# Kernel optimization log

Hardware: AMD Instinct MI355X
Metric: run time of the kernel (lower is better)

## Reference

```python
"""Hybrid bidirectional encoder block (parallel gated token mixers + SwiGLU channel mixer).

Inputs:  x   (BATCH, SEQ, D_MODEL) float32 residual stream
         mem (BATCH, N_MEM, D_MODEL) float32 fixed memory tokens
         per-layer weights carry a leading DEPTH axis; rel_bias (REL_BUCKETS, A_HEADS) is shared by all layers.
Output:  (BATCH, SEQ, D_MODEL)

Per layer:
  h = RMSNorm(x); one combined projection of h -> [q/k/v of mixer A | q/k/v of mixer B | q of mixer C | 3 branch gates]
  A: LongNet mixture of dilated bidirectional sliding windows, (128,1),(512,4),(2048,16), QK-norm, T5 relative bias,
     groups combined per position weighted by their softmax denominators
  B: grouped-query attention, QK-norm, 2-D axial rotary (row = t // GRID_W, col = t % GRID_W), 128-query blocks
  C: cross-attention (4 heads) into RMSNorm(mem), QK-norm
  each branch -> D_MODEL, merged by per-channel sigmoid gates from h, one output projection, residual add
  then pre-RMSNorm SwiGLU FFN with residual add.
"""
import math
import jax, jax.numpy as jnp
from jax import lax
import numpy as np

D_MODEL = 2048
BATCH = 4
SEQ = 4096
DEPTH = 1

HEAD_DIM = 128
N_MEM = 256
GRID_W = 64
DIL_PAIRS = ((128, 1), (512, 4), (2048, 16))
A_HEADS_PER_GROUP = 2
A_HEADS = A_HEADS_PER_GROUP * len(DIL_PAIRS)
A_BLOCK = 64
B_Q_HEADS = 6
B_KV_HEADS = 2
B_QBLOCK = 128
ROPE_THETA = 10000.0
C_HEADS = 4
N_BRANCH = 3
REL_BUCKETS = 32
REL_MAX_DIST = 1024
D_FF = -(-8 * D_MODEL // (3 * 256)) * 256
EPS = 1e-6
NEG = -1e30

A_W = A_HEADS * HEAD_DIM
A_OUT_W = A_HEADS_PER_GROUP * HEAD_DIM
B_QW = B_Q_HEADS * HEAD_DIM
B_KVW = B_KV_HEADS * HEAD_DIM
C_W = C_HEADS * HEAD_DIM
IN_SPLITS = (A_W, A_W, A_W, B_QW, B_KVW, B_KVW, C_W, N_BRANCH * D_MODEL)
IN_W = sum(IN_SPLITS)


def rms_norm(x, g):
    xf = x.astype(jnp.float32)
    y = xf * lax.rsqrt(jnp.mean(xf * xf, axis=-1, keepdims=True) + EPS)
    return (y * g.astype(jnp.float32)).astype(x.dtype)


def split_heads(t, h):
    return t.reshape(t.shape[0], t.shape[1], h, HEAD_DIM)


def t5_bucket(rel):
    """Bidirectional T5 bucket of rel = key_pos - query_pos (int32)."""
    nb = REL_BUCKETS // 2
    ret = jnp.where(rel > 0, nb, 0)
    n = jnp.abs(rel)
    max_exact = nb // 2
    large = max_exact + (jnp.log(jnp.maximum(n, 1).astype(jnp.float32) / max_exact)
                         / math.log(REL_MAX_DIST / max_exact) * (nb - max_exact)).astype(jnp.int32)
    large = jnp.minimum(large, nb - 1)
    return ret + jnp.where(n < max_exact, n, large)


def dilated_group(q, k, v, bias_tab, window, dil):
    """q,k,v: (B,S,h,D). Each query t attends keys t + j*dil, |j| <= window/(2*dil).
    Keys are gathered by stride via a residue-class reshape, then banded blocks.
    Returns normalised output (B,S,h,D) f32 and log-denominator lse (B,S,h) f32."""
    b, s, h, dh = q.shape
    L = s // dil
    radius = window // (2 * dil)
    n = b * dil

    def to_res(t):
        return t.reshape(b, L, dil, h, dh).transpose(0, 2, 1, 3, 4).reshape(n, L, h, dh)

    qr, kr, vr = to_res(q), to_res(k), to_res(v)
    nb = -(-L // A_BLOCK)
    lp = nb * A_BLOCK
    side = -(-radius // A_BLOCK)
    pad = side * A_BLOCK
    wk = (2 * side + 1) * A_BLOCK
    qb = jnp.pad(qr, ((0, 0), (0, lp - L), (0, 0), (0, 0))).reshape(n, nb, A_BLOCK, h, dh)

    def band(t):
        tp = jnp.pad(t, ((0, 0), (pad, lp - L + pad), (0, 0), (0, 0))).reshape(n, nb + 2 * side, A_BLOCK, h, dh)
        return jnp.concatenate([tp[:, i:i + nb] for i in range(2 * side + 1)], axis=2)

    kb, vb = band(kr), band(vr)
    rel = (jnp.arange(wk) - pad)[None, :] - jnp.arange(A_BLOCK)[:, None]
    bias = bias_tab[t5_bucket(rel * dil)].transpose(2, 0, 1).astype(jnp.float32)
    k_pos = jnp.arange(nb)[:, None] * A_BLOCK - pad + jnp.arange(wk)[None, :]
    valid = (jnp.abs(rel) <= radius)[None] & ((k_pos >= 0) & (k_pos < L))[:, None, :]
    sc = jnp.einsum('nbqhd,nbkhd->nbhqk', qb, kb, preferred_element_type=jnp.float32) / math.sqrt(dh)
    sc = jnp.where(valid[None, :, None], sc + bias[None, None], NEG)
    m = jnp.max(sc, axis=-1, keepdims=True)
    p = jnp.exp(sc - m)
    l = jnp.sum(p, axis=-1, keepdims=True)
    o = jnp.einsum('nbhqk,nbkhd->nbqhd', p, vb.astype(jnp.float32))
    o = o / l[..., 0].transpose(0, 1, 3, 2)[..., None]
    lse = (m + jnp.log(l))[..., 0].transpose(0, 1, 3, 2)
    o = o.reshape(n, lp, h, dh)[:, :L]
    lse = lse.reshape(n, lp, h)[:, :L]
    o = o.reshape(b, dil, L, h, dh).transpose(0, 2, 1, 3, 4).reshape(b, s, h, dh)
    lse = lse.reshape(b, dil, L, h).transpose(0, 2, 1, 3).reshape(b, s, h)
    return o, lse


def axial_rope_tables(s):
    rows = s // GRID_W
    r = jnp.repeat(jnp.arange(rows), GRID_W).astype(jnp.float32)
    c = jnp.tile(jnp.arange(GRID_W), rows).astype(jnp.float32)
    nf = HEAD_DIM // 4
    inv = ROPE_THETA ** (-jnp.arange(nf, dtype=jnp.float32) / nf)
    ang = jnp.concatenate([r[:, None] * inv, c[:, None] * inv], axis=-1)
    return jnp.cos(ang), jnp.sin(ang)


def apply_rope(x, cos, sin):
    b, s, h, dh = x.shape
    xf = x.astype(jnp.float32).reshape(b, s, h, dh // 2, 2)
    x0, x1 = xf[..., 0], xf[..., 1]
    c, sn = cos[None, :, None, :], sin[None, :, None, :]
    out = jnp.stack([x0 * c - x1 * sn, x0 * sn + x1 * c], axis=-1)
    return out.reshape(b, s, h, dh).astype(x.dtype)


def gqa_blocks(q, k, v):
    """q (B,S,Hq,D), k/v (B,S,Hkv,D); dense bidirectional attention swept in query blocks."""
    b, s, hq, dh = q.shape
    g = hq // B_KV_HEADS
    nblk = s // B_QBLOCK
    qb = q.reshape(b, nblk, B_QBLOCK, B_KV_HEADS, g, dh).transpose(1, 0, 2, 3, 4, 5)

    def one_block(qq):
        sc = jnp.einsum('bqkgd,bskd->bkgqs', qq, k, preferred_element_type=jnp.float32) / math.sqrt(dh)
        p = jax.nn.softmax(sc, axis=-1)
        return jnp.einsum('bkgqs,bskd->bqkgd', p, v.astype(jnp.float32)).astype(q.dtype)

    o = lax.map(one_block, qb)
    return o.transpose(1, 0, 2, 3, 4, 5).reshape(b, s, hq * dh)


def setup_inputs(seed: int = 0) -> dict:
    key = jax.random.key(seed)
    ks = jax.random.split(key, 24)
    f32 = jnp.float32

    def w(k, shape, fan_in):
        return jax.random.normal(k, shape, f32) * (fan_in ** -0.5)

    def gain(k, shape):
        return 1.0 + 0.05 * jax.random.normal(k, shape, f32)

    Dp = DEPTH
    return {
        "x": jax.random.normal(ks[0], (BATCH, SEQ, D_MODEL), f32),
        "mem": jax.random.normal(ks[1], (BATCH, N_MEM, D_MODEL), f32),
        "rel_bias": 0.5 * jax.random.normal(ks[2], (REL_BUCKETS, A_HEADS), f32),
        "g_mix": gain(ks[3], (Dp, D_MODEL)),
        "w_in": w(ks[4], (Dp, D_MODEL, IN_W), D_MODEL),
        "g_qa": gain(ks[5], (Dp, HEAD_DIM)),
        "g_ka": gain(ks[6], (Dp, HEAD_DIM)),
        "g_qb": gain(ks[7], (Dp, HEAD_DIM)),
        "g_kb": gain(ks[8], (Dp, HEAD_DIM)),
        "g_mem": gain(ks[9], (Dp, D_MODEL)),
        "w_mem_kv": w(ks[10], (Dp, D_MODEL, 2 * C_W), D_MODEL),
        "g_qc": gain(ks[11], (Dp, HEAD_DIM)),
        "g_kc": gain(ks[12], (Dp, HEAD_DIM)),
        "w_br_a": w(ks[13], (Dp, A_OUT_W, D_MODEL), A_OUT_W),
        "w_br_b": w(ks[14], (Dp, B_QW, D_MODEL), B_QW),
        "w_br_c": w(ks[15], (Dp, C_W, D_MODEL), C_W),
        "w_o": w(ks[16], (Dp, D_MODEL, D_MODEL), D_MODEL),
        "g_ffn": gain(ks[17], (Dp, D_MODEL)),
        "w_ffn_in": w(ks[18], (Dp, D_MODEL, 2 * D_FF), D_MODEL),
        "w_ffn_out": w(ks[19], (Dp, D_FF, D_MODEL), D_FF),
    }


def reference(x, mem, rel_bias, g_mix, w_in, g_qa, g_ka, g_qb, g_kb, g_mem, w_mem_kv,
              g_qc, g_kc, w_br_a, w_br_b, w_br_c, w_o, g_ffn, w_ffn_in, w_ffn_out):
    b, s, _ = x.shape
    cos, sin = axial_rope_tables(s)
    offs = np.cumsum((0,) + IN_SPLITS)
    for layer in range(DEPTH):
        h = rms_norm(x, g_mix[layer])
        proj = h @ w_in[layer]
        qa, ka, va, qb, kb, vb, qc, gt = [proj[..., offs[i]:offs[i + 1]] for i in range(len(IN_SPLITS))]

        qa = rms_norm(split_heads(qa, A_HEADS), g_qa[layer])
        ka = rms_norm(split_heads(ka, A_HEADS), g_ka[layer])
        va = split_heads(va, A_HEADS)
        outs, lses = [], []
        for gi, (win, dil) in enumerate(DIL_PAIRS):
            sl = slice(gi * A_HEADS_PER_GROUP, (gi + 1) * A_HEADS_PER_GROUP)
            o, lse = dilated_group(qa[:, :, sl], ka[:, :, sl], va[:, :, sl], rel_bias[:, sl], win, dil)
            outs.append(o)
            lses.append(lse)
        wgt = jax.nn.softmax(jnp.stack(lses), axis=0)
        oa = jnp.sum(wgt[..., None] * jnp.stack(outs), axis=0).reshape(b, s, A_OUT_W).astype(x.dtype)

        qb = apply_rope(rms_norm(split_heads(qb, B_Q_HEADS), g_qb[layer]), cos, sin)
        kb = apply_rope(rms_norm(split_heads(kb, B_KV_HEADS), g_kb[layer]), cos, sin)
        ob = gqa_blocks(qb, kb, split_heads(vb, B_KV_HEADS))

        mkv = rms_norm(mem, g_mem[layer]) @ w_mem_kv[layer]
        kc = rms_norm(split_heads(mkv[..., :C_W], C_HEADS), g_kc[layer])
        vc = split_heads(mkv[..., C_W:], C_HEADS)
        qc = rms_norm(split_heads(qc, C_HEADS), g_qc[layer])
        sc = jnp.einsum('bqhd,bmhd->bhqm', qc, kc, preferred_element_type=jnp.float32) / math.sqrt(HEAD_DIM)
        pc = jax.nn.softmax(sc, axis=-1)
        oc = jnp.einsum('bhqm,bmhd->bqhd', pc, vc.astype(jnp.float32)).reshape(b, s, C_W).astype(x.dtype)

        gates = jax.nn.sigmoid(gt.astype(jnp.float32)).reshape(b, s, N_BRANCH, D_MODEL)
        merged = (gates[:, :, 0] * (oa @ w_br_a[layer]).astype(jnp.float32)
                  + gates[:, :, 1] * (ob @ w_br_b[layer]).astype(jnp.float32)
                  + gates[:, :, 2] * (oc @ w_br_c[layer]).astype(jnp.float32)).astype(x.dtype)
        x = x + merged @ w_o[layer]

        hf = rms_norm(x, g_ffn[layer]) @ w_ffn_in[layer]
        x = x + (jax.nn.silu(hf[..., :D_FF]) * hf[..., D_FF:]) @ w_ffn_out[layer]
    return x
```

## Files before the change

kernel.hip:

```cpp
#include <hip/hip_runtime.h>
#include <cstdio>
#include <cstdint>

#ifndef MK_N_LAUNCHES
#define MK_N_LAUNCHES 1
#endif

#ifndef WGM_BIG
#define WGM_BIG 2
#endif
#ifndef WGM_SMALL
#define WGM_SMALL 2
#endif
#ifndef PROBE_DUP
#define PROBE_DUP -1
#endif
#define LAS __attribute__((address_space(3)))
#define GAS __attribute__((address_space(1)))
typedef unsigned short bf16_t;
typedef short bf16x8 __attribute__((ext_vector_type(8)));
typedef float f32x4 __attribute__((ext_vector_type(4)));
typedef float f32x2 __attribute__((ext_vector_type(2)));
typedef float f32x16 __attribute__((ext_vector_type(16)));
typedef unsigned u32x4 __attribute__((ext_vector_type(4)));
typedef unsigned u32x2 __attribute__((ext_vector_type(2)));
typedef __bf16 bf16x2_t __attribute__((ext_vector_type(2)));

constexpr int NB = 4, SEQ = 4096, DM = 2048, T = NB * SEQ, HD = 128, NMEM = 256, TM = NB * NMEM;
constexpr int INW = 10240, QKVW = 4096, GATEW = 6144, DFF = 5632;
constexpr int OALLW = 1536, O_A = 0, O_B = 256, O_C = 1024;
constexpr int C_QA = 0, C_KA = 768, C_VA = 1536, C_QB = 2304, C_KB = 3072, C_VB = 3328, C_QC = 3584;
constexpr float EPS = 1e-6f;
constexpr float LOG2E = 1.4426950408889634f;
constexpr float QSCALE = 0.08838834764831845f * LOG2E;

constexpr size_t MiB = 1u << 20;
constexpr size_t WS_CTL = 0, CTL_ZERO_BYTES = 1 * MiB;
constexpr size_t WS_SSQ = 512 * 1024;
constexpr size_t WS_ROPE = 1 * MiB;
constexpr size_t WS_BIAS = 1 * MiB + 65536;
constexpr size_t WS_LSE = 2 * MiB;
constexpr size_t WS_WIN = 4 * MiB;
constexpr size_t WS_WMKV = 44 * MiB;
constexpr size_t WS_WBR = 48 * MiB;
constexpr size_t WS_WO = 54 * MiB;
constexpr size_t WS_WFO = 62 * MiB;
constexpr size_t WS_WFI = 452 * MiB;
constexpr size_t WS_QKV = 84 * MiB;
constexpr size_t WS_GATES = 212 * MiB;
constexpr size_t WS_OALL = 404 * MiB;
constexpr size_t WS_END = 496 * MiB;
constexpr size_t DO_HB = 0;
constexpr size_t DO_OG = 64 * MiB;
constexpr size_t DO_MEMN = 88 * MiB;
constexpr size_t DO_MKV = 92 * MiB;
constexpr int CW_BAR = 4096;

__device__ __forceinline__ unsigned cvtpk(float lo, float hi) { f32x2 v = {lo, hi}; bf16x2_t b = __builtin_convertvector(v, bf16x2_t); return __builtin_bit_cast(unsigned, b); }
__device__ __forceinline__ float bf_lo(unsigned w) { return __builtin_bit_cast(float, w << 16); }
__device__ __forceinline__ float bf_hi(unsigned w) { return __builtin_bit_cast(float, w & 0xffff0000u); }
__device__ __forceinline__ float bf2f(bf16_t h) { return __builtin_bit_cast(float, (unsigned)h << 16); }
__device__ __forceinline__ float wave_sum(float v) {
#pragma unroll
    for (int o = 1; o < 64; o <<= 1) v += __shfl_xor(v, o);
    return v;
}
#define LDS_WAIT() asm volatile("s_waitcnt lgkmcnt(0)" ::: "memory")
#define VM_WAIT() asm volatile("s_waitcnt vmcnt(0)" ::: "memory")

struct Args { const float* in[20]; float* out; unsigned char* ws; int ph_lo, ph_hi; };
struct Frame {
    LAS unsigned char* lds;
    const __attribute__((address_space(4))) Args* a;
    GAS unsigned char* ws; GAS float* out;
    int tid, lane, wave, vcu, G;
};
#define F_x         ((const float*)(const GAS float*)F.a->in[0])
#define F_mem       ((const float*)(const GAS float*)F.a->in[1])
#define F_rel_bias  ((const float*)(const GAS float*)F.a->in[2])
#define F_g_mix     ((const float*)(const GAS float*)F.a->in[3])
#define F_w_in      ((const float*)(const GAS float*)F.a->in[4])
#define F_g_qa      ((const float*)(const GAS float*)F.a->in[5])
#define F_g_ka      ((const float*)(const GAS float*)F.a->in[6])
#define F_g_qb      ((const float*)(const GAS float*)F.a->in[7])
#define F_g_kb      ((const float*)(const GAS float*)F.a->in[8])
#define F_g_mem     ((const float*)(const GAS float*)F.a->in[9])
#define F_w_mem_kv  ((const float*)(const GAS float*)F.a->in[10])
#define F_g_qc      ((const float*)(const GAS float*)F.a->in[11])
#define F_g_kc      ((const float*)(const GAS float*)F.a->in[12])
#define F_w_br_a    ((const float*)(const GAS float*)F.a->in[13])
#define F_w_br_b    ((const float*)(const GAS float*)F.a->in[14])
#define F_w_br_c    ((const float*)(const GAS float*)F.a->in[15])
#define F_w_o       ((const float*)(const GAS float*)F.a->in[16])
#define F_g_ffn     ((const float*)(const GAS float*)F.a->in[17])
#define F_w_ffn_in  ((const float*)(const GAS float*)F.a->in[18])
#define F_w_ffn_out ((const float*)(const GAS float*)F.a->in[19])
#define F_ctl   ((unsigned*)(GAS unsigned*)(F.ws + WS_CTL))
#define F_ssq   ((float*)(GAS float*)(F.ws + WS_SSQ))
#define F_rope  ((f32x2*)(GAS f32x2*)(F.ws + WS_ROPE))
#define F_biasT ((float*)(GAS float*)(F.ws + WS_BIAS))
#define F_lse   ((float*)(GAS float*)(F.ws + WS_LSE))
#define F_Win   ((bf16_t*)(GAS bf16_t*)(F.ws + WS_WIN))
#define F_Wmkv  ((bf16_t*)(GAS bf16_t*)(F.ws + WS_WMKV))
#define F_Wbr   ((bf16_t*)(GAS bf16_t*)(F.ws + WS_WBR))
#define F_Wo    ((bf16_t*)(GAS bf16_t*)(F.ws + WS_WO))
#define F_Wfo   ((bf16_t*)(GAS bf16_t*)(F.ws + WS_WFO))
#define F_Wfi   ((bf16_t*)(GAS bf16_t*)(F.ws + WS_WFI))
#define F_QKV   ((bf16_t*)(GAS bf16_t*)(F.ws + WS_QKV))
#define F_GATES ((bf16_t*)(GAS bf16_t*)(F.ws + WS_GATES))
#define F_OALL  ((bf16_t*)(GAS bf16_t*)(F.ws + WS_OALL))
#define F_OG    ((bf16_t*)(GAS bf16_t*)((GAS unsigned char*)F.out + DO_OG))
#define F_HB1   ((bf16_t*)(GAS bf16_t*)((GAS unsigned char*)F.out + DO_HB))
#define F_HB2   F_HB1
#define HB_SPLIT 16384
#define F_MEMN  ((bf16_t*)(GAS bf16_t*)((GAS unsigned char*)F.out + DO_MEMN))
#define F_MKV   ((bf16_t*)(GAS bf16_t*)((GAS unsigned char*)F.out + DO_MKV))
#define F_X1B   ((bf16_t*)(GAS bf16_t*)(F.ws + WS_QKV))
#define F_ACT   ((bf16_t*)(GAS bf16_t*)(F.ws + WS_GATES))
#define F_out   ((float*)F.out)

namespace pg8 {
constexpr int BM = 256, BK = 64, HALF = 128, HTB = HALF * BK * 2, STAGE_BYTES = 8 * HTB, NXCD = 8;
__host__ __device__ __forceinline__ int lds_byte(int r, int c) { const int st = (r >> 4) * 2 + (c >> 5), rr = r & 15, cc = c & 31, ob = rr * 64 + cc * 2; return st * 1024 + (ob ^ (((ob >> 9) & 1) << 5)); }
__host__ __device__ __forceinline__ void stage_rc(int b, int& R, int& C) { const int st = b / 1024, sb = b % 1024, swz = sb ^ (((sb >> 9) & 1) << 5); R = (st >> 1) * 16 + swz / 64; C = (st & 1) * 32 + (swz % 64) / 2; }
__host__ __device__ __forceinline__ int perm32(int rho) { const int n = rho >> 4, i = rho & 15; return 8 * (i >> 2) + 4 * n + (i & 3); }

struct Unit { int pm, pn, br; };
struct Gemm { const bf16_t* A; const bf16_t* Bt; int lda, ldb, M, N, K; const bf16_t* A2; int pm_split; int nbr; };
struct StaticOrder {
    int nM, nN, nwg, G, c, WGM, nbr;
    __device__ void init(int M, int N, int G_, int c_, int wgm_) { nM = M / BM; nN = N / BM; nwg = nM * nN; G = G_; c = c_; WGM = wgm_; nbr = 1; }
    __device__ bool next(int i, Unit& u) const {
        const int ti = (nbr == 3) ? i / 3 : i; u.br = i - ti * nbr;
        const long L = (long)ti * G + c; if (L >= nwg) return false;
        int wgid = (int)L; { const int q = nwg / NXCD, r = nwg % NXCD, xcd = wgid % NXCD, off = wgid / NXCD; wgid = (xcd < r ? xcd * (q + 1) : r * (q + 1) + (xcd - r) * q) + off; }
        const int nig = WGM * nN, gid = wgid / nig, fm = gid * WGM, gsz = (nM - fm) < WGM ? (nM - fm) : WGM;
        u.pm = fm + ((wgid % nig) % gsz); u.pn = (wgid % nig) / gsz; return true;
    }
};

template <class Epi>
__device__ __forceinline__ void gemm_phase(LAS unsigned char* lds, const Gemm g, const StaticOrder& S, const Epi& E, const int tid) {
    const int wid = __builtin_amdgcn_readfirstlane(tid >> 6), lane = tid & 63, wr = wid >> 2, wc = wid & 3, fr = lane & 15, fq = lane >> 4;
    const int K = g.K;
#define PG8_K0(u_) ((g.nbr == 3) ? ((u_).br == 0 ? 0 : ((u_).br == 1 ? 4 : 16)) : 0)
#define PG8_NT(u_) ((g.nbr == 3) ? ((u_).br == 0 ? 4 : ((u_).br == 1 ? 12 : 8)) : K / BK)
    unsigned voffA, voffB;
    { int R, C; stage_rc(tid * 16, R, C); const int Rb = (R & ~31) + perm32(R & 31); voffA = (unsigned)(R * g.lda + C) * 2u; voffB = (unsigned)(Rb * g.ldb + C) * 2u; }
    const size_t rstep_voffA = (size_t)64 * g.lda * 2, rstep_voffB = (size_t)64 * g.ldb * 2;
    const size_t kstep = (size_t)(BK * 2);
    const size_t hstepA = (size_t)HALF * g.lda * 2, hstepB = (size_t)HALF * g.ldb * 2;
    const size_t tstepA = 2 * hstepA, tstepB = 2 * hstepB;
    const unsigned ldsw = (unsigned)wid * 1024u;
    const int aoff = lds_byte(wr * 64 + fr, fq * 8), boff = lds_byte(wc * 32 + fr, fq * 8);
#define PG8_SA(b, h) (((b) * 2 + (h)) * HTB)
#define PG8_SB(b, h) ((4 + (b) * 2 + (h)) * HTB)
#define PG8_STAGE_(bufoff, gbase, voff, rstep) do { _Pragma("unroll") for (int _i = 0; _i < 2; ++_i) \
        __builtin_amdgcn_global_load_lds((const unsigned*)((const char*)(gbase) + (size_t)_i * (rstep) + (voff)), (LAS unsigned*)(lds + (bufoff) + ldsw + _i * 8192), 16, 0, 0); } while (0)
#define PG8_STAGE(bufoff, gbase, voff) PG8_STAGE_(bufoff, gbase, voff, rstep_##voff)
#define PG8_LDA(dst, b, h) do { _Pragma("unroll") for (int m = 0; m < 4; ++m) _Pragma("unroll") for (int k = 0; k < 2; ++k) dst[m][k] = *(const LAS bf16x8*)(lds + PG8_SA(b, h) + aoff + m * 2048 + k * 1024); } while (0)
#define PG8_LDB(dst, b, h) do { _Pragma("unroll") for (int n = 0; n < 2; ++n) _Pragma("unroll") for (int k = 0; k < 2; ++k) dst[n][k] = *(const LAS bf16x8*)(lds + PG8_SB(b, h) + boff + n * 2048 + k * 1024); } while (0)
#define PG8_MMA(ai, bj, At, Bt) do { __builtin_amdgcn_s_setprio(1); _Pragma("unroll") for (int m = 0; m < 4; ++m) _Pragma("unroll") for (int n = 0; n < 2; ++n) _Pragma("unroll") for (int k = 0; k < 2; ++k) \
        acc[ai][bj][m][n] = __builtin_amdgcn_mfma_f32_16x16x32_bf16(Bt[n][k], At[m][k], acc[ai][bj][m][n], 0, 0, 0); __builtin_amdgcn_s_setprio(0); } while (0)
#define PG8_WAIT_V(n) asm volatile("s_waitcnt vmcnt(" #n ")" ::: "memory")
#define PG8_WAIT_L(n) asm volatile("s_waitcnt lgkmcnt(" #n ")" ::: "memory")
#define PG8_BAR __builtin_amdgcn_s_barrier()
#define PG8_SCHED __builtin_amdgcn_sched_barrier(0)
    Unit cur, nxt; int ui = 0;
    if (!S.next(0, cur)) return;
    f32x4 acc[2][2][4][2];
#pragma unroll
    for (int a = 0; a < 2; ++a)
#pragma unroll
        for (int b = 0; b < 2; ++b)
#pragma unroll
            for (int m = 0; m < 4; ++m)
#pragma unroll
                for (int n = 0; n < 2; ++n) acc[a][b][m][n] = (f32x4){0.f, 0.f, 0.f, 0.f};
    bf16x8 At[4][2], B0[2][2], B1[2][2];
#define PG8_AOF(pm_) ((pm_) < g.pm_split ? (const char*)g.A + (size_t)(pm_) * tstepA : (const char*)g.A2 + (size_t)((pm_) - g.pm_split) * tstepA)
    int nt = PG8_NT(cur);
    const char* cA = PG8_AOF(cur.pm) + (size_t)PG8_K0(cur) * kstep; const char* cB = (const char*)g.Bt + (size_t)cur.pn * tstepB + (size_t)PG8_K0(cur) * kstep;
    PG8_STAGE(PG8_SB(0, 0), cB, voffB); PG8_STAGE(PG8_SB(0, 1), cB + hstepB, voffB); PG8_STAGE(PG8_SA(0, 0), cA, voffA); PG8_STAGE(PG8_SA(0, 1), cA + hstepA, voffA);
    if (wr == 1) PG8_BAR;
    PG8_WAIT_V(2); PG8_BAR;
    PG8_STAGE(PG8_SB(1, 0), cB + kstep, voffB); PG8_STAGE(PG8_SA(1, 0), cA + kstep, voffA); PG8_STAGE(PG8_SB(1, 1), cB + hstepB + kstep, voffB);
    PG8_WAIT_V(6); PG8_BAR;
    for (;;) {
        const bool has_next = S.next(ui + 1, nxt);
        const char* nA = has_next ? PG8_AOF(nxt.pm) + (size_t)PG8_K0(nxt) * kstep : cA; const char* nB = has_next ? (const char*)g.Bt + (size_t)nxt.pn * tstepB + (size_t)PG8_K0(nxt) * kstep : cB;
        for (int t = 0; t < nt; t += 2) {
            const bool last = (t == nt - 2);
            const char* a1 = cA + (size_t)(t + 1) * kstep;
            const char* a2 = last ? nA : cA + (size_t)(t + 2) * kstep; const char* b2 = last ? nB : cB + (size_t)(t + 2) * kstep;
            const char* a3 = a2 + kstep; const char* b3 = b2 + kstep;
            PG8_LDB(B0, 0, 0); PG8_LDB(B1, 0, 1); PG8_SCHED; PG8_LDA(At, 0, 0); PG8_STAGE(PG8_SA(1, 1), a1 + hstepA, voffA);
            PG8_WAIT_V(8); PG8_WAIT_L(0); PG8_BAR; PG8_MMA(0, 0, At, B0); PG8_MMA(0, 1, At, B1); PG8_BAR; PG8_SCHED;
            PG8_LDA(At, 0, 1); PG8_STAGE(PG8_SB(0, 0), b2, voffB); PG8_STAGE(PG8_SB(0, 1), b2 + hstepB, voffB); PG8_STAGE(PG8_SA(0, 0), a2, voffA);
            PG8_WAIT_V(8); PG8_WAIT_L(0); PG8_BAR; PG8_MMA(1, 0, At, B0); PG8_MMA(1, 1, At, B1); PG8_BAR; PG8_SCHED;
            PG8_LDB(B0, 1, 0); PG8_LDB(B1, 1, 1); PG8_SCHED; PG8_LDA(At, 1, 0); PG8_STAGE(PG8_SA(0, 1), a2 + hstepA, voffA);
            PG8_WAIT_V(8); PG8_WAIT_L(0); PG8_BAR; PG8_MMA(0, 0, At, B0); PG8_MMA(0, 1, At, B1); PG8_BAR; PG8_SCHED;
            PG8_LDA(At, 1, 1); PG8_STAGE(PG8_SB(1, 0), b3, voffB); PG8_STAGE(PG8_SB(1, 1), b3 + hstepB, voffB); PG8_STAGE(PG8_SA(1, 0), a3, voffA);
            PG8_WAIT_V(8); PG8_WAIT_L(0); PG8_BAR; PG8_MMA(1, 0, At, B0); PG8_MMA(1, 1, At, B1); PG8_BAR; PG8_SCHED;
            if (E.hook_at(t + 2)) E.hook(acc, cur, t + 2, wr, wc, fr, fq);
        }
        if (wr == 0) PG8_BAR;
        E(acc, cur, wr, wc, fr, fq);
        if (!has_next) break;
#pragma unroll
        for (int a = 0; a < 2; ++a)
#pragma unroll
            for (int b = 0; b < 2; ++b)
#pragma unroll
                for (int m = 0; m < 4; ++m)
#pragma unroll
                    for (int n = 0; n < 2; ++n) acc[a][b][m][n] = (f32x4){0.f, 0.f, 0.f, 0.f};
        cur = nxt; cA = nA; cB = nB; nt = PG8_NT(cur); ++ui;
        if (wr == 1) PG8_BAR;
    }
    PG8_WAIT_V(0);
    PG8_BAR;
#undef PG8_SA
#undef PG8_SB
#undef PG8_STAGE
#undef PG8_STAGE_
#undef PG8_AOF
#undef PG8_K0
#undef PG8_NT
#undef PG8_LDA
#undef PG8_LDB
#undef PG8_MMA
#undef PG8_WAIT_V
#undef PG8_WAIT_L
#undef PG8_BAR
#undef PG8_SCHED
}
}

constexpr int RING_BYTES = 131072, LDSCTL_OFF = RING_BYTES, XCH_OFF = RING_BYTES + 1024, LDS_BYTES = 147456;
enum EpiMode { E_PROJ = 0, E_MKV, E_BR, E_WO, E_FFI, E_FFO };
__device__ __forceinline__ float sigmoidf_(float v) { return __builtin_amdgcn_rcpf(1.0f + __builtin_amdgcn_exp2f(-v * LOG2E)); }
__device__ __forceinline__ float sum_fq(float s) {
    s += __int_as_float(__builtin_amdgcn_ds_swizzle(__float_as_int(s), 0x401F));
    const auto rr = __builtin_amdgcn_permlane32_swap(__float_as_uint(s), __float_as_uint(s), false, false);
    const unsigned x = rr[0], y = rr[1];
    return __uint_as_float(x) + __uint_as_float(y);
}
struct EpiRT {
    int mode; const Frame* Fp; bool dry;
    __device__ __forceinline__ bool hook_at(int kt) const { (void)kt; return false; }
    __device__ __forceinline__ void hook(f32x4 (&acc)[2][2][4][2], const pg8::Unit& u, int kt, int wr, int wc, int fr, int fq) const {
        const Frame& F = *Fp;
        int ln_ = (int)__builtin_amdgcn_mbcnt_hi(~0u, __builtin_amdgcn_mbcnt_lo(~0u, 0u)); asm volatile("" : "+v"(ln_));
        const int fr_ = ln_ & 15, fq_ = ln_ >> 4; (void)fr; (void)fq;
        const int rowb = u.pm * 256 + wr * 64 + fr_, colb = u.pn * 256 + wc * 32 + 8 * fq_, gi = (kt == 4) ? 0 : 1;
#pragma unroll
        for (int ai = 0; ai < 2; ++ai) {
            u32x4 ga[4][2], gb[4][2];
#pragma unroll
            for (int m = 0; m < 4; ++m)
#pragma unroll
                for (int bj = 0; bj < 2; ++bj) { const bf16_t* gp = F_GATES + (size_t)(rowb + ai * 128 + m * 16) * GATEW + gi * DM + colb + bj * 128; ga[m][bj] = *(const u32x4*)gp; gb[m][bj] = *(const u32x4*)(gp + DM); }
#pragma unroll
            for (int m = 0; m < 4; ++m)
#pragma unroll
                for (int bj = 0; bj < 2; ++bj) { const u32x4 a = ga[m][bj], b = gb[m][bj];
                    f32x4 r0, r1;
                    r0[0] = bf_lo(a.x) * __builtin_amdgcn_rcpf(bf_lo(b.x)); r0[1] = bf_hi(a.x) * __builtin_amdgcn_rcpf(bf_hi(b.x)); r0[2] = bf_lo(a.y) * __builtin_amdgcn_rcpf(bf_lo(b.y)); r0[3] = bf_hi(a.y) * __builtin_amdgcn_rcpf(bf_hi(b.y));
                    r1[0] = bf_lo(a.z) * __builtin_amdgcn_rcpf(bf_lo(b.z)); r1[1] = bf_hi(a.z) * __builtin_amdgcn_rcpf(bf_hi(b.z)); r1[2] = bf_lo(a.w) * __builtin_amdgcn_rcpf(bf_lo(b.w)); r1[3] = bf_hi(a.w) * __builtin_amdgcn_rcpf(bf_hi(b.w));
                    acc[ai][bj][m][0] *= r0; acc[ai][bj][m][1] *= r1; }
            asm volatile("" ::: "memory"); }
    }
    __device__ __forceinline__ void operator()(const f32x4 (&acc)[2][2][4][2], const pg8::Unit& u, int wr, int wc, int fr0, int fq0) const {
        const Frame& F = *Fp;
        int ln_ = (int)__builtin_amdgcn_mbcnt_hi(~0u, __builtin_amdgcn_mbcnt_lo(~0u, 0u)); asm volatile("" : "+v"(ln_));
        const int fr = ln_ & 15, fq = ln_ >> 4; (void)fr0; (void)fq0;
        const int rowb = u.pm * 256 + wr * 64 + fr, colb = u.pn * 256 + wc * 32 + 8 * fq;
        if (mode == E_PROJ || mode == E_MKV) {
            const bool gate = (mode == E_PROJ) && (u.pn >= 16);
            bf16_t* base; int ld, c0; const float* gptr = nullptr; bool rope = false; float sc = 1.f;
            if (mode == E_MKV) { base = F_MKV; ld = 1024; c0 = colb; if (u.pn < 2) gptr = F_g_kc; }
            else if (!gate) { base = F_QKV; ld = QKVW; c0 = colb; const int pn = u.pn;
                if (pn < 3) { gptr = F_g_qa; sc = QSCALE; } else if (pn < 6) gptr = F_g_ka; else if (pn < 9) {} else if (pn < 12) { gptr = F_g_qb; rope = true; sc = QSCALE; }
                else if (pn == 12) { gptr = F_g_kb; rope = true; } else if (pn == 13) {} else { gptr = F_g_qc; sc = QSCALE; } }
            else { base = F_GATES; ld = GATEW; c0 = colb - QKVW; }
            f32x4 g0 = {1.f, 1.f, 1.f, 1.f}, g1 = g0;
            LAS float* P = (LAS float*)(F.lds + XCH_OFF);
            if (gptr) {
#pragma unroll
                for (int ai = 0; ai < 2; ++ai)
#pragma unroll
                    for (int m = 0; m < 4; ++m)
#pragma unroll
                        for (int bj = 0; bj < 2; ++bj) { const f32x4 a = acc[ai][bj][m][0], b = acc[ai][bj][m][1];
                            float ss = (a[0] * a[0] + a[1] * a[1]) + (a[2] * a[2] + a[3] * a[3]) + (b[0] * b[0] + b[1] * b[1]) + (b[2] * b[2] + b[3] * b[3]);
                            ss = sum_fq(ss);
                            if (fq == 0) P[(ai * 128 + wr * 64 + m * 16 + fr) * 8 + bj * 4 + wc] = ss; }
                asm volatile("s_waitcnt lgkmcnt(0)" ::: "memory"); __builtin_amdgcn_s_barrier(); asm volatile("" ::: "memory");
                g0 = *(const f32x4*)(gptr + wc * 32 + 8 * fq); g1 = *(const f32x4*)(gptr + wc * 32 + 8 * fq + 4);
            }
#pragma unroll
            for (int ai = 0; ai < 2; ++ai)
#pragma unroll
                for (int m = 0; m < 4; ++m) { const int row = rowb + ai * 128 + m * 16; bf16_t* rowp = base + (size_t)row * ld + c0;
                    f32x4 cs0 = {1.f, 0.f, 1.f, 0.f}, cs1 = cs0;
                    if (rope) { const int s = row & (SEQ - 1), pos = (wc < 2) ? (s >> 6) : (s & 63); const float* rp = (const float*)(F_rope + pos * 32 + 16 * (wc & 1) + 4 * fq);
                        cs0 = *(const f32x4*)rp; cs1 = *(const f32x4*)(rp + 4); }
#pragma unroll
                    for (int bj = 0; bj < 2; ++bj) { f32x4 v0 = acc[ai][bj][m][0], v1 = acc[ai][bj][m][1];
                        if (gate) {
#pragma unroll
                            for (int j = 0; j < 4; ++j) { v0[j] = sigmoidf_(v0[j]); v1[j] = sigmoidf_(v1[j]); } }
                        else if (gptr) { const f32x4 q = *(const LAS f32x4*)(P + (ai * 128 + wr * 64 + m * 16 + fr) * 8 + bj * 4);
                            const float r = sc / sqrtf(((q[0] + q[1]) + (q[2] + q[3])) * (1.0f / HD) + EPS); v0 = v0 * g0 * r; v1 = v1 * g1 * r;
                            if (rope) { f32x4 t0, t1;
                                t0[0] = v0[0] * cs0[0] - v0[1] * cs0[1]; t0[1] = v0[0] * cs0[1] + v0[1] * cs0[0]; t0[2] = v0[2] * cs0[2] - v0[3] * cs0[3]; t0[3] = v0[2] * cs0[3] + v0[3] * cs0[2];
                                t1[0] = v1[0] * cs1[0] - v1[1] * cs1[1]; t1[1] = v1[0] * cs1[1] + v1[1] * cs1[0]; t1[2] = v1[2] * cs1[2] - v1[3] * cs1[3]; t1[3] = v1[2] * cs1[3] + v1[3] * cs1[2];
                                v0 = t0; v1 = t1; } }
                        u32x4 w; w.x = cvtpk(v0[0], v0[1]); w.y = cvtpk(v0[2], v0[3]); w.z = cvtpk(v1[0], v1[1]); w.w = cvtpk(v1[2], v1[3]);
                        *(u32x4*)(rowp + bj * 128) = w; } }
        } else if (mode == E_BR) {
            const int br = u.br;
            const GAS char* gb_ = (const GAS char*)F_GATES + ((size_t)(u.pm * 256 + wr * 64) * GATEW + br * DM + u.pn * 256 + wc * 32) * 2;
            GAS char* pb_ = (GAS char*)F_GATES + ((size_t)(u.pm * 256 + wr * 64) * GATEW + u.pn * 256 + wc * 32) * 2;
            const unsigned gl_ = (unsigned)(fr * GATEW + 8 * fq) * 2u;
#pragma unroll
            for (int ai = 0; ai < 2; ++ai) {
                u32x4 gw[4][2], pw[4][2];
#pragma unroll
                for (int m = 0; m < 4; ++m)
#pragma unroll
                    for (int bj = 0; bj < 2; ++bj) gw[m][bj] = *(const GAS u32x4*)(gb_ + ((size_t)(ai * 128 + m * 16) * GATEW + bj * 128) * 2 + gl_);
                if (br > 0) {
#pragma unroll
                    for (int m = 0; m < 4; ++m)
#pragma unroll
                        for (int bj = 0; bj < 2; ++bj) pw[m][bj] = *(const GAS u32x4*)(pb_ + ((size_t)(ai * 128 + m * 16) * GATEW + bj * 128) * 2 + gl_);
                } else {
#pragma unroll
                    for (int m = 0; m < 4; ++m)
#pragma unroll
                        for (int bj = 0; bj < 2; ++bj) pw[m][bj] = (u32x4){0u, 0u, 0u, 0u};
                }
#pragma unroll
                for (int m = 0; m < 4; ++m)
#pragma unroll
                    for (int bj = 0; bj < 2; ++bj) { const u32x4 g = gw[m][bj], p = pw[m][bj];
                        const f32x4 g0 = {bf_lo(g.x), bf_hi(g.x), bf_lo(g.y), bf_hi(g.y)}, g1 = {bf_lo(g.z), bf_hi(g.z), bf_lo(g.w), bf_hi(g.w)};
                        const f32x4 p0 = {bf_lo(p.x), bf_hi(p.x), bf_lo(p.y), bf_hi(p.y)}, p1 = {bf_lo(p.z), bf_hi(p.z), bf_lo(p.w), bf_hi(p.w)};
                        const f32x4 v0 = acc[ai][bj][m][0] * g0 + p0, v1 = acc[ai][bj][m][1] * g1 + p1;
                        u32x4 w; w.x = cvtpk(v0[0], v0[1]); w.y = cvtpk(v0[2], v0[3]); w.z = cvtpk(v1[0], v1[1]); w.w = cvtpk(v1[2], v1[3]);
                        *(GAS u32x4*)(pb_ + ((size_t)(ai * 128 + m * 16) * GATEW + bj * 128) * 2 + gl_) = w; }
                asm volatile("" ::: "memory"); }
        } else if (mode == E_WO) {
#pragma unroll
            for (int ai = 0; ai < 2; ++ai) {
                f32x4 xa[4][2][2];
#pragma unroll
                for (int m = 0; m < 4; ++m)
#pragma unroll
                    for (int bj = 0; bj < 2; ++bj) { const float* xp = F_x + (size_t)(rowb + ai * 128 + m * 16) * DM + colb + bj * 128; xa[m][bj][0] = *(const f32x4*)xp; xa[m][bj][1] = *(const f32x4*)(xp + 4); }
#pragma unroll
                for (int m = 0; m < 4; ++m) { const size_t row = (size_t)(rowb + ai * 128 + m * 16); float s = 0.f;
#pragma unroll
                    for (int bj = 0; bj < 2; ++bj) { const int c = colb + bj * 128;
                        const f32x4 v0 = acc[ai][bj][m][0] + xa[m][bj][0], v1 = acc[ai][bj][m][1] + xa[m][bj][1];
                        u32x4 w; w.x = cvtpk(v0[0], v0[1]); w.y = cvtpk(v0[2], v0[3]); w.z = cvtpk(v1[0], v1[1]); w.w = cvtpk(v1[2], v1[3]);
                        *(u32x4*)(F_X1B + row * DM + c) = w;
                        s += (v0[0] * v0[0] + v0[1] * v0[1]) + (v0[2] * v0[2] + v0[3] * v0[3]) + (v1[0] * v1[0] + v1[1] * v1[1]) + (v1[2] * v1[2] + v1[3] * v1[3]); }
                    s = sum_fq(s);
                    if (fq == 0 && !dry) atomicAdd(F_ssq + row, s); }
                asm volatile("" ::: "memory"); }
        } else if (mode == E_FFI) {
            float rr[2][4];
#pragma unroll
            for (int ai = 0; ai < 2; ++ai)
#pragma unroll
                for (int m = 0; m < 4; ++m) rr[ai][m] = F_ssq[rowb + ai * 128 + m * 16];
#pragma unroll
            for (int ai = 0; ai < 2; ++ai)
#pragma unroll
                for (int m = 0; m < 4; ++m) { const size_t row = (size_t)(rowb + ai * 128 + m * 16);
                    const float r = __builtin_amdgcn_rsqf(rr[ai][m] * (1.0f / DM) + EPS);
                    f32x4 o[2];
#pragma unroll
                    for (int n = 0; n < 2; ++n)
#pragma unroll
                        for (int j = 0; j < 4; ++j) { const float gt = acc[ai][0][m][n][j] * r, up = acc[ai][1][m][n][j] * r; o[n][j] = gt * sigmoidf_(gt) * up; }
                    u32x4 w; w.x = cvtpk(o[0][0], o[0][1]); w.y = cvtpk(o[0][2], o[0][3]); w.z = cvtpk(o[1][0], o[1][1]); w.w = cvtpk(o[1][2], o[1][3]);
                    *(u32x4*)(F_ACT + row * DFF + u.pn * 128 + wc * 32 + 8 * fq) = w; }
        } else {
            const float k_ = dry ? 0.f : 1.f;
            const GAS char* xb_ = (const GAS char*)F_X1B + ((size_t)(u.pm * 256 + wr * 64) * DM + u.pn * 256 + wc * 32) * 2;
            const unsigned xl_ = (unsigned)(fr * DM + 8 * fq) * 2u;
            u32x4 xa[2][4][2];
#pragma unroll
            for (int ai = 0; ai < 2; ++ai)
#pragma unroll
                for (int m = 0; m < 4; ++m)
#pragma unroll
                    for (int bj = 0; bj < 2; ++bj) xa[ai][m][bj] = *(const GAS u32x4*)(xb_ + ((size_t)(ai * 128 + m * 16) * DM + bj * 128) * 2 + xl_);
#pragma unroll
            for (int ai = 0; ai < 2; ++ai) {
#pragma unroll
                for (int m = 0; m < 4; ++m)
#pragma unroll
                    for (int bj = 0; bj < 2; ++bj) { float* op = F_out + (size_t)(rowb + ai * 128 + m * 16) * DM + colb + bj * 128; const u32x4 g = xa[ai][m][bj];
                        const f32x4 x0 = {bf_lo(g.x), bf_hi(g.x), bf_lo(g.y), bf_hi(g.y)}, x1 = {bf_lo(g.z), bf_hi(g.z), bf_lo(g.w), bf_hi(g.w)};
                        *(f32x4*)op = acc[ai][bj][m][0] * k_ + x0; *(f32x4*)(op + 4) = acc[ai][bj][m][1] * k_ + x1; }
                asm volatile("" ::: "memory"); }
        }
    }
};

#define XB_TMO      128
#define XB_XCNT(j)  (256  + 64 * (j))
#define XB_XSUB(j)  (1280 + 64 * (j))
#define XB_XGEN(j)  (2304 + 64 * (j))
#define XB_TOP      3328
#define XB_TOPGEN   3392
#define XCD_BAR_WORDS 3456
#define XB_SPIN_CAP (1u << 18)
__device__ __forceinline__ unsigned xb_ld(unsigned* p)              { return __hip_atomic_load(p, __ATOMIC_RELAXED, __HIP_MEMORY_SCOPE_AGENT); }
__device__ __forceinline__ unsigned xb_add(unsigned* p, unsigned v) { return __hip_atomic_fetch_add(p, v, __ATOMIC_RELAXED, __HIP_MEMORY_SCOPE_AGENT); }
__device__ __forceinline__ unsigned xb_xcc_id() { return (unsigned)__builtin_amdgcn_s_getreg((3 << 11) | 20) & 0xFu; }
#define XB_SPIN(cond, bar) do { unsigned _sp = 0; while (cond) { __builtin_amdgcn_s_sleep(1); \
    if ((++_sp & 255u) == 0u) { if (xb_ld(&(bar)[XB_TMO])) break; if (_sp > XB_SPIN_CAP) { atomicAdd(&(bar)[XB_TMO], 1u); break; } } } } while (0)
struct XcdBarrier { unsigned* bar; unsigned x; volatile LAS unsigned* st; };
__device__ __forceinline__ XcdBarrier xcd_barrier_post(unsigned* bar, volatile LAS unsigned* st) {
    XcdBarrier b; b.bar = bar; b.x = xb_xcc_id(); b.st = st;
    if (threadIdx.x == 0) (void)xb_add(&bar[XB_XCNT(b.x)], 1u);
    return b;
}
__device__ __forceinline__ void xcd_barrier_complete(unsigned* bar, unsigned x, unsigned& nloc, unsigned& nx) {
    const unsigned G = gridDim.x * gridDim.y * gridDim.z;
    unsigned sum, cnt, mine, sp = 0u;
    for (;;) {
        sum = 0u; cnt = 0u; mine = 0u;
#pragma unroll
        for (unsigned j = 0; j < 16; ++j) { const unsigned c = xb_ld(&bar[XB_XCNT(j)]); sum += c; cnt += (c > 0u) ? 1u : 0u; mine = (j == x) ? c : mine; }
        if (sum == G) break;
        __builtin_amdgcn_s_sleep(1);
        if ((++sp & 255u) == 0u) { if (xb_ld(&bar[XB_TMO])) break; if (sp > XB_SPIN_CAP) { atomicAdd(&bar[XB_TMO], 1u); break; } }
    }
    nloc = mine > 0u ? mine : 1u; nx = cnt > 0u ? cnt : 1u;
}
__device__ __forceinline__ void xcd_barrier(const XcdBarrier& b) {
    asm volatile("s_waitcnt vmcnt(0)" ::: "memory");
    __syncthreads();
    if (threadIdx.x == 0) {
        unsigned* bar = b.bar;
        __builtin_amdgcn_s_waitcnt(0);
        unsigned nloc = b.st[0], nx = b.st[1];
        if (nloc == 0u) { xcd_barrier_complete(bar, b.x, nloc, nx); b.st[0] = nloc; b.st[1] = nx; }
        const unsigned old = xb_add(&bar[XB_XSUB(b.x)], 1u);
        const unsigned gen = old / nloc;
        if (old + 1u == (gen + 1u) * nloc) {
            __builtin_amdgcn_fence(__ATOMIC_RELEASE, "agent");
            asm volatile("s_waitcnt vmcnt(0)" ::: "memory");
            const unsigned og = xb_add(&bar[XB_TOP], 1u);
            const unsigned tg = og / nx;
            if (og + 1u == (tg + 1u) * nx) xb_add(&bar[XB_TOPGEN], 1u);
            else XB_SPIN(xb_ld(&bar[XB_TOPGEN]) == tg, bar);
            __builtin_amdgcn_fence(__ATOMIC_ACQUIRE, "agent");
            xb_add(&bar[XB_XGEN(b.x)], 1u);
            asm volatile("s_waitcnt vmcnt(0)" ::: "memory");
        } else {
            XB_SPIN(xb_ld(&bar[XB_XGEN(b.x)]) == gen, bar);
            __builtin_amdgcn_fence(__ATOMIC_ACQUIRE, "agent");
            asm volatile("s_waitcnt vmcnt(0)" ::: "memory");
        }
    }
    __syncthreads();
}

struct TJob { const float* src; bf16_t* dst; const float* gain; int N, ldk, k0, n0, drow; };
__device__ __forceinline__ TJob tjob_plain(const float* W, int N, bf16_t* WT, int ldk, int item) { const int nblk = N / 32, kb = item / nblk, nb = item % nblk; return TJob{W, WT, nullptr, N, ldk, 64 * kb, 32 * nb, 32 * nb}; }
constexpr int TJ_IN = (DM / 64) * (INW / 32), TJ_MKV = (DM / 64) * (1024 / 32), TJ_FO = (DFF / 64) * (DM / 32), TJ_N0 = TJ_IN + TJ_MKV + TJ_FO;
constexpr int TJ_A = (256 / 64) * (DM / 32), TJ_B = (768 / 64) * (DM / 32), TJ_C = (512 / 64) * (DM / 32), TJ_O = (DM / 64) * (DM / 32), TJ_FI = (DM / 64) * (2 * DFF / 32);
constexpr int TJ_N1 = TJ_A + TJ_B + TJ_C + TJ_O + TJ_FI;
__device__ __forceinline__ TJob tjob(const Frame& F, int list, int it) {
    if (list == 0) { if (it < TJ_IN) return tjob_plain(F_w_in, INW, F_Win, DM, it); if (it < TJ_IN + TJ_MKV) return tjob_plain(F_w_mem_kv, 1024, F_Wmkv, DM, it - TJ_IN); return tjob_plain(F_w_ffn_out, DM, F_Wfo, DFF, it - TJ_IN - TJ_MKV); }
    int r = it;
    if (r < TJ_A) return tjob_plain(F_w_br_a, DM, F_Wbr + O_A, OALLW, r); r -= TJ_A;
    if (r < TJ_B) return tjob_plain(F_w_br_b, DM, F_Wbr + O_B, OALLW, r); r -= TJ_B;
    if (r < TJ_C) return tjob_plain(F_w_br_c, DM, F_Wbr + O_C, OALLW, r); r -= TJ_C;
    if (r < TJ_O) return tjob_plain(F_w_o, DM, F_Wo, DM, r); r -= TJ_O;
    const int nblk = (2 * DFF) / 32, kb = r / nblk, nb = r % nblk, n0 = 32 * nb; const int isup = n0 >= DFF, h0 = isup ? n0 - DFF : n0;
    return TJob{F_w_ffn_in, F_Wfi, F_g_ffn, 2 * DFF, DM, 64 * kb, n0, 256 * (h0 / 128) + (isup ? 128 : 0) + (h0 % 128)};
}
__device__ __forceinline__ void tjob_load(const TJob& j, float (&v)[32], int lane) {
    const float* p = j.src + (size_t)(j.k0 + (lane >> 5)) * j.N + j.n0 + (lane & 31);
#pragma unroll
    for (int i = 0; i < 32; ++i) v[i] = __builtin_nontemporal_load(&p[(size_t)(2 * i) * j.N]);
}
__device__ __forceinline__ void tjob_store(const TJob& j, const float (&v)[32], LAS float* scr, int lane) {
    if (j.gain) {
#pragma unroll
        for (int i = 0; i < 32; ++i) scr[(2 * i + (lane >> 5)) * 33 + (lane & 31)] = v[i] * j.gain[j.k0 + 2 * i + (lane >> 5)];
    } else {
#pragma unroll
        for (int i = 0; i < 32; ++i) scr[(2 * i + (lane >> 5)) * 33 + (lane & 31)] = v[i];
    }
    LDS_WAIT(); asm volatile("" ::: "memory");
    const int c = lane & 7;
#pragma unroll
    for (int q = 0; q < 4; ++q) { const int n = (lane >> 3) + 8 * q; const LAS float* s = scr + (8 * c) * 33 + n;
        u32x4 o; o.x = cvtpk(s[0 * 33], s[1 * 33]); o.y = cvtpk(s[2 * 33], s[3 * 33]); o.z = cvtpk(s[4 * 33], s[5 * 33]); o.w = cvtpk(s[6 * 33], s[7 * 33]);
        *(u32x4*)(j.dst + (size_t)(j.drow + n) * j.ldk + j.k0 + 8 * c) = o; }
    LDS_WAIT(); asm volatile("" ::: "memory");
}
__device__ __forceinline__ void tjob_run(const Frame& F, int list, int njobs, int gw, int NGW) {
    LAS float* scr = (LAS float*)(F.lds + F.wave * 16384);
    float va[32], vb[32];
    int it = gw; if (it >= njobs) return;
    TJob ja = tjob(F, list, it), jb = ja; tjob_load(ja, va, F.lane);
    for (;;) {
        const bool hb = it + NGW < njobs; if (hb) { jb = tjob(F, list, it + NGW); tjob_load(jb, vb, F.lane); }
        tjob_store(ja, va, scr, F.lane); if (!hb) break; it += NGW;
        const bool ha = it + NGW < njobs; if (ha) { ja = tjob(F, list, it + NGW); tjob_load(ja, va, F.lane); }
        tjob_store(jb, vb, scr, F.lane); if (!ha) break; it += NGW;
    }
}
__device__ __forceinline__ void rms_row_to_bf16(const float* xrow, const float* g, bf16_t* orow, int lane) {
    const f32x4* xr = (const f32x4*)xrow + lane; const f32x4* gr = (const f32x4*)g + lane;
    f32x4 v[8]; float s = 0.f;
#pragma unroll
    for (int j = 0; j < 8; ++j) { v[j] = __builtin_nontemporal_load(&xr[64 * j]); s += (v[j].x * v[j].x + v[j].y * v[j].y) + (v[j].z * v[j].z + v[j].w * v[j].w); }
    const float r = 1.0f / sqrtf(wave_sum(s) * (1.0f / DM) + EPS);
    u32x2* o8 = (u32x2*)orow + lane;
#pragma unroll
    for (int j = 0; j < 8; ++j) { const f32x4 gg = gr[64 * j]; u32x2 w; w.x = cvtpk(v[j].x * r * gg.x, v[j].y * r * gg.y); w.y = cvtpk(v[j].z * r * gg.z, v[j].w * r * gg.w); o8[64 * j] = w; }
}
__device__ __forceinline__ int t5_bucket(int rel) {
    const int nb = 16, max_exact = 8; int ret = rel > 0 ? nb : 0; const int n = rel < 0 ? -rel : rel;
    int large = max_exact + (int)(logf((float)(n > 1 ? n : 1) / (float)max_exact) / logf(1024.0f / 8.0f) * (float)(nb - max_exact));
    large = large < nb - 1 ? large : nb - 1;
    return ret + (n < max_exact ? n : large);
}
__device__ __forceinline__ void p0_convert_late(const Frame& F, int rank, int nrank) {
    tjob_run(F, 1, TJ_N1, rank * 8 + F.wave, nrank * 8);
}
__device__ __forceinline__ void p0_prologue(const Frame& F) {
    const int gw = F.vcu * 8 + F.wave, NGW = F.G * 8;
    tjob_run(F, 0, TJ_N0, gw, NGW);
    for (int m = gw; m < T + TM; m += NGW) {
        if (m < T) rms_row_to_bf16(F_x + (size_t)m * DM, F_g_mix, (m < HB_SPLIT ? F_HB1 + (size_t)m * DM : F_HB2 + (size_t)(m - HB_SPLIT) * DM), F.lane);
        else rms_row_to_bf16(F_mem + (size_t)(m - T) * DM, F_g_mem, F_MEMN + (size_t)(m - T) * DM, F.lane);
    }
    const int gt = (F.vcu * 512 + F.tid), NGT = F.G * 512;
    for (int i = gt; i < 64 * 32; i += NGT) { const int p = i >> 5, fi = i & 31;
        double inv = 1.0; for (int q = 0; q < fi; ++q) inv *= 0.74989420933245582;
        const double ang = (double)p * inv;
        const int kq = (int)(ang * 0.63661977236758134 + 0.5); const double r = ang - (double)kq * 1.5707963267948966, r2 = r * r;
        double sn = 1.0, cs = 1.0;
        for (int q = 10; q >= 1; --q) { sn = 1.0 - sn * r2 / (double)((2 * q) * (2 * q + 1)); cs = 1.0 - cs * r2 / (double)((2 * q - 1) * (2 * q)); }
        sn *= r;
        const int qd = kq & 3; const double c = qd == 0 ? cs : (qd == 1 ? -sn : (qd == 2 ? -cs : sn)), s = qd == 0 ? sn : (qd == 1 ? cs : (qd == 2 ? -sn : -cs));
        F_rope[i] = (f32x2){(float)c, (float)s}; }
    for (int i = gt; i < 6 * 160; i += NGT) { const int hh = i / 160, idx = i % 160; const int g = hh >> 1; const int dil = g == 0 ? 1 : (g == 1 ? 4 : 16);
        float v = 0.f; if (idx <= 128) v = F_rel_bias[t5_bucket((idx - 64) * dil) * 6 + hh] * LOG2E; F_biasT[i] = v; }
}

__device__ __forceinline__ int crow(int r, int hi) { return (r & 3) + 8 * (r >> 2) + 4 * hi; }
namespace attnb {
using s16x4  = __attribute__((ext_vector_type(4))) short;
constexpr int D = 128, NW = 8, QBLK = 32, KVBLK = 64;
constexpr float THRL = 8.f * 1.4426950408889634f;
constexpr int SDEPTH = 2;
constexpr size_t SHM_V = KVBLK * D * 2, SHM_K = KVBLK * D * 2, SHM_ATTN = 2 * SHM_V + 2 * SHM_K + NW * 64 * 4;
#define KSWZ(row, colB) ((row) * 256 + ((colB) ^ (((row) & 7) << 4)))
#define SBAR() __builtin_amdgcn_sched_barrier(0)
__device__ __forceinline__ unsigned cvtpk_a(float lo, float hi) { unsigned r; asm volatile("v_cvt_pk_bf16_f32 %0, %1, %2" : "=v"(r) : "v"(lo), "v"(hi)); return r; }
__device__ __forceinline__ void partialSM(f32x16& p0, f32x16& p1, float& m_reg, float& mn, float& alpha) {
  float pmax = p0[0]; for (int r = 1; r < 16; ++r) pmax = fmaxf(pmax, p0[r]); for (int r = 0; r < 16; ++r) pmax = fmaxf(pmax, p1[r]);
  { auto rr = __builtin_amdgcn_permlane32_swap(__float_as_uint(pmax), __float_as_uint(pmax), false, false);
    pmax = fmaxf(__uint_as_float(rr[0]), __uint_as_float(rr[1])); }
  if (__builtin_expect(__all(pmax - m_reg <= THRL), 1)) { mn = m_reg; alpha = 1.f; }
  else { mn = fmaxf(m_reg, pmax); alpha = __builtin_amdgcn_exp2f(m_reg - mn); m_reg = mn; }
  for (int r = 0; r < 16; ++r) p0[r] = p0[r] - mn; for (int r = 0; r < 16; ++r) p1[r] = p1[r] - mn;
  for (int r = 0; r < 16; ++r) p0[r] = __builtin_amdgcn_exp2f(p0[r]);
}
__device__ __forceinline__ void finishSM(f32x16& p0, f32x16& p1, float alpha, float& l_reg, bf16x8& pa0, bf16x8& pa1, bf16x8& pa2, bf16x8& pa3) {
  for (int r = 0; r < 16; ++r) p1[r] = __builtin_amdgcn_exp2f(p1[r]);
  float ps = 0; for (int r = 0; r < 16; ++r) ps += p0[r]; for (int r = 0; r < 16; ++r) ps += p1[r];
  { auto rr = __builtin_amdgcn_permlane32_swap(__float_as_uint(ps), __float_as_uint(ps), false, false);
    ps = __uint_as_float(rr[0]) + __uint_as_float(rr[1]); }
  l_reg = l_reg * alpha + ps;
#define PK4(P, BASE, OUT) do { unsigned a0 = cvtpk_a(P[BASE + 0], P[BASE + 1]), a1 = cvtpk_a(P[BASE + 2], P[BASE + 3]);   \
    unsigned b0 = cvtpk_a(P[BASE + 4], P[BASE + 5]), b1 = cvtpk_a(P[BASE + 6], P[BASE + 7]);                              \
    auto r0 = __builtin_amdgcn_permlane32_swap(a0, b0, false, false); auto r1 = __builtin_amdgcn_permlane32_swap(a1, b1, false, false); \
    u32x4 w = {r0[0], r1[0], r0[1], r1[1]}; OUT = *reinterpret_cast<bf16x8*>(&w); } while (0)
  PK4(p0, 0, pa0); PK4(p0, 8, pa1); PK4(p1, 0, pa2); PK4(p1, 8, pa3);
#undef PK4
}
__device__ __forceinline__ void qkt(f32x16& p0, f32x16& p1, const bf16_t* Ks, const bf16x8* qr, int r32, int hi) {
  p0 = f32x16{}; p1 = f32x16{};
  for (int d0 = 0; d0 < 8; ++d0) { int cb = (d0 * 16 + hi * 8) * 2;
    bf16x8 b0 = *reinterpret_cast<const bf16x8*>((const char*)Ks + KSWZ(r32, cb));
    bf16x8 b1 = *reinterpret_cast<const bf16x8*>((const char*)Ks + KSWZ(32 + r32, cb));
    p0 = __builtin_amdgcn_mfma_f32_32x32x16_bf16(b0, qr[d0], p0, 0, 0, 0);
    p1 = __builtin_amdgcn_mfma_f32_32x32x16_bf16(b1, qr[d0], p1, 0, 0, 0); }
}
__device__ __forceinline__ int v_st(int k, int c) { const int kk = (k & ~0xC) | ((k & 4) << 1) | ((k & 8) >> 1); return ((kk >> 3) * 4 + (c >> 5)) * 512 + ((kk & 7) * 32 + (c & 31)) * 2; }
__device__ __forceinline__ int v_rd_base(int lane) { return ((lane & 3) << 3) | (((lane >> 2) & 3) << 6) | (((lane >> 4) & 1) << 5) | (((lane >> 5) & 1) << 8); }
constexpr int v_rd_off(int d0, int ks, int half) { return d0 * 512 + ks * 4096 + half * 2048; }
template <int OFF> __device__ __forceinline__ s16x4 tr_read(int vb) {
  s16x4 r; asm volatile("ds_read_b64_tr_b16 %0, %1 offset:%2" : "=&v"(r) : "v"(vb), "i"(OFF) : "memory"); return r;
}
template <int D0> __device__ __forceinline__ void pv_one(f32x16& od, int vb, bf16x8 pa0, bf16x8 pa1, bf16x8 pa2, bf16x8 pa3) {
  const s16x4 l0 = tr_read<v_rd_off(D0, 0, 0)>(vb), h0 = tr_read<v_rd_off(D0, 0, 1)>(vb), l1 = tr_read<v_rd_off(D0, 1, 0)>(vb), h1 = tr_read<v_rd_off(D0, 1, 1)>(vb);
  const s16x4 l2 = tr_read<v_rd_off(D0, 2, 0)>(vb), h2 = tr_read<v_rd_off(D0, 2, 1)>(vb), l3 = tr_read<v_rd_off(D0, 3, 0)>(vb), h3 = tr_read<v_rd_off(D0, 3, 1)>(vb);
  asm volatile("s_waitcnt lgkmcnt(0)" ::: "memory"); SBAR();
#define PK(L, H) (bf16x8){L[0], L[1], L[2], L[3], H[0], H[1], H[2], H[3]}
  od = __builtin_amdgcn_mfma_f32_32x32x16_bf16(pa0, PK(l0, h0), od, 0, 0, 0);
  od = __builtin_amdgcn_mfma_f32_32x32x16_bf16(pa1, PK(l1, h1), od, 0, 0, 0);
  od = __builtin_amdgcn_mfma_f32_32x32x16_bf16(pa2, PK(l2, h2), od, 0, 0, 0);
  od = __builtin_amdgcn_mfma_f32_32x32x16_bf16(pa3, PK(l3, h3), od, 0, 0, 0);
#undef PK
}
__device__ __forceinline__ void pv_d0(f32x16* o, int vb, bf16x8 pa0, bf16x8 pa1, bf16x8 pa2, bf16x8 pa3) {
  pv_one<0>(o[0], vb, pa0, pa1, pa2, pa3); pv_one<1>(o[1], vb, pa0, pa1, pa2, pa3); pv_one<2>(o[2], vb, pa0, pa1, pa2, pa3); pv_one<3>(o[3], vb, pa0, pa1, pa2, pa3);
}
template <int LDQ, int LDK, int LDO>
__device__ __forceinline__ void attn_dense_body(const bf16_t* __restrict__ Qb, const bf16_t* __restrict__ Kh, const bf16_t* __restrict__ Vh,
                                                bf16_t* __restrict__ Ob, int seq, char* lds, const int tid) {
  const int wid = tid >> 6, lane = tid & 63, r32 = lane & 31, hi = lane >> 5;
  bf16_t* V_lds = (bf16_t*)lds; bf16_t* K_lds = (bf16_t*)(lds + 2 * SHM_V);
  float* ws = (float*)(lds + 2 * SHM_V + 2 * SHM_K) + wid * 64; float* li_l = ws; float* al_l = ws + 32;
  float m_reg = -1e30f, l_reg = 0; f32x16 o[4] = {}; bf16x8 qr[8];
  const bf16_t* Qw = Qb + (long)(wid * QBLK + r32) * LDQ + hi * 8;
#pragma unroll
  for (int d0 = 0; d0 < 8; ++d0) qr[d0] = *reinterpret_cast<const bf16x8*>(Qw + d0 * 16);
  const int sr = tid >> 4, sc = (tid & 15) * 8, vst0 = v_st(sr, sc), vst1 = v_st(32 + sr, sc);
  const int vb0 = (int)(uintptr_t)V_lds + v_rd_base(lane);
  struct { bf16x8 vs0, vs1, ks0, ks1; } sr_[SDEPTH];
#define SLOAD(i, k0) do { sr_[i].vs0 = *reinterpret_cast<const bf16x8*>(&Vh[(long)((k0) + sr) * LDK + sc]); sr_[i].vs1 = *reinterpret_cast<const bf16x8*>(&Vh[(long)((k0) + 32 + sr) * LDK + sc]); \
    sr_[i].ks0 = *reinterpret_cast<const bf16x8*>(&Kh[(long)((k0) + sr) * LDK + sc]); sr_[i].ks1 = *reinterpret_cast<const bf16x8*>(&Kh[(long)((k0) + 32 + sr) * LDK + sc]); } while (0)
#define SWRITE(b, i) do { *(bf16x8*)((char*)V_lds + (b) * SHM_V + vst0) = sr_[i].vs0;          \
    *(bf16x8*)((char*)V_lds + (b) * SHM_V + vst1) = sr_[i].vs1; int kc = sc * 2;               \
    *(bf16x8*)((char*)K_lds + (b) * SHM_K + KSWZ(sr, kc)) = sr_[i].ks0;                       \
    *(bf16x8*)((char*)K_lds + (b) * SHM_K + KSWZ(32 + sr, kc)) = sr_[i].ks1; } while (0)
#define SWAIT() do { asm volatile("s_waitcnt vmcnt(4)" ::: "memory"); } while (0)
#define RESC(a) do { if (__any((a) < 1.f)) { if (hi == 0) al_l[r32] = (a); asm volatile("s_waitcnt lgkmcnt(0)" ::: "memory"); \
    for (int d = 0; d < 4; ++d) for (int r = 0; r < 16; ++r) o[d][r] *= al_l[crow(r, hi)]; } } while (0)
  f32x16 pA0, pA1, pB0, pB1; float mnA, mnB, alA, alB; bf16x8 pa0, pa1, pa2, pa3; const int NT = seq / KVBLK;
  constexpr int SE = 0, SO = SDEPTH - 1;
  SLOAD(SE, 0); asm volatile("s_waitcnt vmcnt(0)" ::: "memory"); SWRITE(0, SE); __syncthreads();
  qkt(pA0, pA1, K_lds, qr, r32, hi); partialSM(pA0, pA1, m_reg, mnA, alA);
  SLOAD(SO, KVBLK); if (2 < NT) SLOAD(SE, 2 * KVBLK);
  SWAIT(); SWRITE(1, SO); __syncthreads();
  for (int j = 1; j + 1 < NT; j += 2) {
    SBAR(); qkt(pB0, pB1, (bf16_t*)((char*)K_lds + SHM_K), qr, r32, hi);
    finishSM(pA0, pA1, alA, l_reg, pa0, pa1, pa2, pa3); SBAR();
    SLOAD(SO, (j + SDEPTH) * KVBLK); SBAR();
    pv_d0(o, vb0, pa0, pa1, pa2, pa3); partialSM(pB0, pB1, m_reg, mnB, alB);
    __syncthreads(); SWAIT(); SWRITE(0, SE);
    RESC(alB); __syncthreads();
    SBAR(); qkt(pA0, pA1, K_lds, qr, r32, hi);
    finishSM(pB0, pB1, alB, l_reg, pa0, pa1, pa2, pa3); SBAR();
    if (j + 3 < NT) SLOAD(SE, (j + 1 + SDEPTH) * KVBLK); SBAR();
    pv_d0(o, vb0 + (int)SHM_V, pa0, pa1, pa2, pa3); partialSM(pA0, pA1, m_reg, mnA, alA);
    __syncthreads(); SWAIT(); SWRITE(1, SO);
    RESC(alA); __syncthreads();
  }
  SBAR(); qkt(pB0, pB1, (bf16_t*)((char*)K_lds + SHM_K), qr, r32, hi);
  finishSM(pA0, pA1, alA, l_reg, pa0, pa1, pa2, pa3); SBAR();
  pv_d0(o, vb0, pa0, pa1, pa2, pa3); partialSM(pB0, pB1, m_reg, mnB, alB);
  __syncthreads(); RESC(alB);
  finishSM(pB0, pB1, alB, l_reg, pa0, pa1, pa2, pa3); SBAR();
  pv_d0(o, vb0 + (int)SHM_V, pa0, pa1, pa2, pa3);
  if (hi == 0) li_l[r32] = l_reg; asm volatile("s_waitcnt lgkmcnt(0)" ::: "memory");
  float rli[16];
#pragma unroll
  for (int r = 0; r < 16; ++r) rli[r] = __builtin_amdgcn_rcpf(li_l[crow(r, hi)]);
  GAS bf16_t* Ow = (GAS bf16_t*)(Ob + (long)(wid * QBLK + 4 * hi) * LDO + r32);
  asm volatile("" : "+v"(Ow));
#pragma unroll
  for (int r = 0; r < 16; ++r) { GAS bf16_t* rowp = Ow + (long)((r & 3) + 8 * (r >> 2)) * LDO;
    for (int d0 = 0; d0 < 4; ++d0) rowp[d0 * 32] = (bf16_t)(cvtpk(o[d0][r] * rli[r], 0.f) & 0xffffu); }
#undef SLOAD
#undef SWRITE
#undef SWAIT
#undef RESC
}
#undef KSWZ
#undef SBAR
}

__device__ __forceinline__ void attn_b_unit(const Frame& F, int b, int h, int qb) {
    const bf16_t* Q = F_QKV + (size_t)(b * SEQ + qb * 256) * QKVW + C_QB + h * HD;
    const bf16_t* K = F_QKV + (size_t)(b * SEQ) * QKVW + C_KB + (h / 3) * HD;
    bf16_t* O = F_OALL + (size_t)(b * SEQ + qb * 256) * OALLW + O_B + h * HD;
    int t_ = F.tid; asm volatile("" : "+v"(t_));
    attnb::attn_dense_body<QKVW, QKVW, OALLW>(Q, K, K + (C_VB - C_KB), O, SEQ, (char*)F.lds, t_);
}
__device__ __forceinline__ void attn_c_unit(const Frame& F, int b, int h, int qb) {
    const bf16_t* Q = F_QKV + (size_t)(b * SEQ + qb * 256) * QKVW + C_QC + h * HD;
    const bf16_t* K = F_MKV + (size_t)(b * NMEM) * 1024 + h * HD;
    bf16_t* O = F_OALL + (size_t)(b * SEQ + qb * 256) * OALLW + O_C + h * HD;
    int t_ = F.tid; asm volatile("" : "+v"(t_));
    attnb::attn_dense_body<QKVW, 1024, OALLW>(Q, K, K + 512, O, NMEM, (char*)F.lds, t_);
}
typedef short v4i16_t __attribute__((ext_vector_type(4)));
__device__ __forceinline__ void attn_item_a(const Frame& F, int item, int lane, LAS unsigned char* vl) {
    const int r32 = lane & 31, hi = lane >> 5;
    const int hh = item / 512, idx = item % 512, g = hh >> 1; const int dil = g == 0 ? 1 : (g == 1 ? 4 : 16); const int L = SEQ / dil, nqb = L / 32;
    const int n = idx / nqb, qb = idx % nqb, b = n / dil, rr = n % dil;
    const int tok0 = b * SEQ + rr, q0 = qb * 32, tile0 = q0 - 64;
    const bf16_t* base = F_QKV;
    const int qtok = tok0 + (q0 + r32) * dil;
    const bf16_t* qp = base + (size_t)qtok * QKVW + C_QA + hh * HD + 8 * hi;
    bf16x8 qf[8], kfA[8]; u32x4 vr[8];
#define A_LOADK(KF, pos0_) do { int kp_ = (pos0_) + r32; kp_ = kp_ < 0 ? 0 : (kp_ >= L ? L - 1 : kp_); const bf16_t* kptr_ = base + (size_t)(tok0 + kp_ * dil) * QKVW + C_KA + hh * HD + 8 * hi; \
        _Pragma("unroll") for (int s = 0; s < 8; ++s) KF[s] = *(const bf16x8*)(kptr_ + 16 * s); } while (0)
#define A_LOADV(VR, pos0_) do { _Pragma("unroll") for (int i = 0; i < 8; ++i) { int kp_ = (pos0_) + 4 * i + (lane >> 4); kp_ = kp_ < 0 ? 0 : (kp_ >= L ? L - 1 : kp_); \
        VR[i] = *(const u32x4*)(base + (size_t)(tok0 + kp_ * dil) * QKVW + C_VA + hh * HD + 8 * (lane & 15)); } } while (0)
    A_LOADK(kfA, tile0); A_LOADV(vr, tile0);
#pragma unroll
    for (int s = 0; s < 8; ++s) qf[s] = *(const bf16x8*)(qp + 16 * s);
    LAS float* bl = (LAS float*)(vl + 8704);
    { const float* bT = F_biasT + hh * 160; for (int i = lane; i < 160; i += 64) bl[i] = bT[i]; }
    f32x16 o[4];
#pragma unroll
    for (int d = 0; d < 4; ++d)
#pragma unroll
        for (int r = 0; r < 16; ++r) o[d][r] = 0.f;
    float mrun = -1e30f, lrun = 0.f;
    LAS unsigned char* vwr = vl + (lane >> 4) * 272 + (lane & 15) * 16;
    LAS unsigned char* vrd = vl + (4 * hi + ((lane & 15) >> 2)) * 272 + (16 * ((lane >> 4) & 1) + 4 * (lane & 3)) * 2;
#pragma unroll 1
    for (int j = 0; j < 5; ++j) {
        const int pos0 = tile0 + 32 * j;
#pragma unroll
        for (int i = 0; i < 8; ++i) *(LAS u32x4*)(vwr + i * 4 * 272) = vr[i];
        if (j + 1 < 5) { A_LOADV(vr, pos0 + 32); }
        f32x16 p;
#pragma unroll
        for (int r = 0; r < 16; ++r) p[r] = 0.f;
#pragma unroll
        for (int s = 0; s < 8; ++s) p = __builtin_amdgcn_mfma_f32_32x32x16_bf16(kfA[s], qf[s], p, 0, 0, 0);
        if (j + 1 < 5) { A_LOADK(kfA, pos0 + 32); }
        bool valid[16]; float tmax = -1e30f;
#pragma unroll
        for (int r = 0; r < 16; ++r) { const int kk = pos0 + crow(r, hi), rel = kk - (q0 + r32); valid[r] = (kk >= 0) && (kk < L) && (rel >= -64) && (rel <= 64);
            const int bi = rel < -64 ? 0 : (rel > 64 ? 128 : rel + 64); p[r] += bl[bi]; if (valid[r]) tmax = fmaxf(tmax, p[r]); }
        tmax = fmaxf(tmax, __shfl_xor(tmax, 32));
        const float mnew = fmaxf(mrun, tmax), alpha = __builtin_amdgcn_exp2f(mrun - mnew);
        float rs = 0.f;
#pragma unroll
        for (int r = 0; r < 16; ++r) { const float e_ = valid[r] ? __builtin_amdgcn_exp2f(p[r] - mnew) : 0.f; p[r] = e_; rs += e_; }
        rs += __shfl_xor(rs, 32);
        lrun = lrun * alpha + rs; mrun = mnew;
#pragma unroll
        for (int d = 0; d < 4; ++d)
#pragma unroll
            for (int r = 0; r < 16; ++r) o[d][r] *= alpha;
        unsigned pw[8];
#pragma unroll
        for (int i = 0; i < 8; ++i) pw[i] = cvtpk(p[2 * i], p[2 * i + 1]);
#pragma unroll
        for (int s = 0; s < 2; ++s) {
            const bf16x8 pb = __builtin_bit_cast(bf16x8, (u32x4){pw[4 * s], pw[4 * s + 1], pw[4 * s + 2], pw[4 * s + 3]});
#pragma unroll
            for (int d = 0; d < 4; ++d) {
                const v4i16_t lo = __builtin_amdgcn_ds_read_tr16_b64_v4i16((LAS v4i16_t*)(vrd + (16 * s) * 272 + d * 64));
                const v4i16_t hv = __builtin_amdgcn_ds_read_tr16_b64_v4i16((LAS v4i16_t*)(vrd + (16 * s + 8) * 272 + d * 64));
                const bf16x8 vf = {lo[0], lo[1], lo[2], lo[3], hv[0], hv[1], hv[2], hv[3]};
                o[d] = __builtin_amdgcn_mfma_f32_32x32x16_bf16(vf, pb, o[d], 0, 0, 0); }
        }
    }
#undef A_LOADK
#undef A_LOADV
    const float inv = 1.0f / lrun;
    bf16_t* op = F_OG + (size_t)qtok * 768 + hh * HD;
#pragma unroll
    for (int d = 0; d < 4; ++d)
#pragma unroll
        for (int r = 0; r < 16; r += 2) { const int dd = 32 * d + crow(r, hi); *(unsigned*)(op + dd) = cvtpk(o[d][r] * inv, o[d][r + 1] * inv); }
    if (hi == 0) F_lse[(size_t)qtok * 6 + hh] = mrun + __builtin_amdgcn_logf(lrun);
}
__device__ __forceinline__ void attn_a_chunk(const Frame& F, int ch) {
    const int b = ch >> 4, s = (ch >> 3) & 1, c8 = ch & 7;
    int ln_ = F.lane; asm volatile("" : "+v"(ln_));
    LAS unsigned char* vl = F.lds + F.wave * 16384;
    for (int j = F.wave; j < 48; j += 8) { const int g = j >> 4, k = j & 15, hh = 2 * g + s;
        int idx;
        if (g == 0) idx = b * 128 + 16 * c8 + k; else if (g == 1) idx = (b * 4 + (k >> 2)) * 32 + 4 * c8 + (k & 3); else idx = (b * 16 + k) * 8 + c8;
        attn_item_a(F, hh * 512 + idx, ln_, vl); }
    VM_WAIT(); __syncthreads();
    if (F.tid == 0) { __builtin_amdgcn_fence(__ATOMIC_ACQUIRE, "agent"); VM_WAIT(); }
    __syncthreads();
    const int lane = ln_;
    const int tb = b * SEQ + 512 * c8 + F.wave;
    float w0, w1, w2;
    { const size_t t = (size_t)(tb + 8 * lane); const float l0 = F_lse[t * 6 + s], l1 = F_lse[t * 6 + 2 + s], l2 = F_lse[t * 6 + 4 + s];
      const float mx = fmaxf(l0, fmaxf(l1, l2)); w0 = __builtin_amdgcn_exp2f(l0 - mx); w1 = __builtin_amdgcn_exp2f(l1 - mx); w2 = __builtin_amdgcn_exp2f(l2 - mx);
      const float inv = 1.0f / (w0 + w1 + w2); w0 *= inv; w1 *= inv; w2 *= inv; }
    for (int j0 = 0; j0 < 64; j0 += 8) {
        unsigned ra[8], rb[8], rc[8];
#pragma unroll
        for (int q = 0; q < 8; ++q) { const bf16_t* og = F_OG + (size_t)(tb + 8 * (j0 + q)) * 768 + s * HD; ra[q] = ((const unsigned*)og)[lane]; rb[q] = ((const unsigned*)(og + 256))[lane]; rc[q] = ((const unsigned*)(og + 512))[lane]; }
#pragma unroll
        for (int q = 0; q < 8; ++q) { const int j = j0 + q;
            const float a0 = __builtin_bit_cast(float, __builtin_amdgcn_readlane(__builtin_bit_cast(int, w0), j)), a1 = __builtin_bit_cast(float, __builtin_amdgcn_readlane(__builtin_bit_cast(int, w1), j)),
                        a2 = __builtin_bit_cast(float, __builtin_amdgcn_readlane(__builtin_bit_cast(int, w2), j));
            ((unsigned*)(F_OALL + (size_t)(tb + 8 * j) * OALLW + O_A + s * HD))[lane] =
                cvtpk(a0 * bf_lo(ra[q]) + a1 * bf_lo(rb[q]) + a2 * bf_lo(rc[q]), a0 * bf_hi(ra[q]) + a1 * bf_hi(rb[q]) + a2 * bf_hi(rc[q])); }
    }
    __syncthreads();
}
__device__ __forceinline__ void p2_attention(const Frame& F) {
    constexpr int NBI = NB * 6 * 16, NCI = NB * 4 * 16, NCH = 64;
    int u0, ustep, nu, bh0 = -1, c0 = 0, cstep = 1, nc = 0, a0 = 0, astep = 1, na = 0, fw = -1, fn = 1;
    if (F.G == 256) { const int xg = F.vcu >> 5, li = F.vcu & 31; bh0 = xg;
        if (li < 24) { u0 = 2 * li; ustep = 1; nu = 2; }
        else { u0 = 0; ustep = 1; nu = 0; const int i = li - 24, lc = xg * 8 + i; c0 = 4 * lc; nc = 4; a0 = (xg >> 1) * 16 + (xg & 1) * 8 + i; na = 1; fw = lc * 8 + F.wave; fn = 512; } }
    else { u0 = F.vcu; ustep = F.G; nu = (NBI - F.vcu + F.G - 1) / F.G; if (nu < 0) nu = 0; c0 = F.vcu; cstep = F.G; nc = (NCI - F.vcu + F.G - 1) / F.G; if (nc < 0) nc = 0;
        a0 = F.vcu; astep = F.G; na = (NCH - F.vcu + F.G - 1) / F.G; if (na < 0) na = 0; fw = F.vcu * 8 + F.wave; fn = F.G * 8; }
    for (int k = 0; k < nu; ++k) { const int u = u0 + k * ustep; int b, h, qb;
        if (bh0 >= 0) { b = bh0 >> 1; h = (bh0 & 1) * 3 + (u >> 4); qb = u & 15; } else { const int bh = u >> 4; b = bh / 6; h = bh % 6; qb = u & 15; }
        attn_b_unit(F, b, h, qb); }
    for (int k = 0; k < nc; ++k) { const int c = c0 + k * cstep, bh = c >> 4; attn_c_unit(F, bh >> 2, bh & 3, c & 15); }
    __syncthreads();
    for (int k = 0; k < na; ++k) attn_a_chunk(F, a0 + k * astep);
}


enum Phase { PH_PRO = 0, PH_PROJ, PH_ATTN, PH_BR, PH_WO, PH_FFI, PH_FFO, PH_COUNT };

__global__ void __launch_bounds__(512, 2) mk_fwd(Args args) {
    extern __shared__ __attribute__((aligned(16))) unsigned char lds_raw[];
    Frame F0;
    F0.lds = (LAS unsigned char*)lds_raw;
    F0.tid = threadIdx.x; F0.lane = F0.tid & 63; F0.wave = __builtin_amdgcn_readfirstlane(F0.tid >> 6);
    F0.G = gridDim.x; { const int bx = blockIdx.x; F0.vcu = (F0.G % 8 == 0) ? (bx % 8) * (F0.G / 8) + bx / 8 : bx; }
    F0.a = (const __attribute__((address_space(4))) Args*)__builtin_amdgcn_kernarg_segment_ptr(); F0.ws = (GAS unsigned char*)args.ws; F0.out = (GAS float*)args.out;

    for (int u = F0.tid; u < (LDS_BYTES - LDSCTL_OFF) / 4; u += 512) ((LAS unsigned*)(F0.lds + LDSCTL_OFF))[u] = 0u;
    __syncthreads();
    const int lo = args.ph_lo, hi = args.ph_hi;
    const bool use_bar = (hi - lo) > 1;
    XcdBarrier bar; bar.bar = ((unsigned*)(GAS unsigned*)(F0.ws + WS_CTL)) + CW_BAR; bar.x = 0; bar.st = (volatile LAS unsigned*)(F0.lds + LDSCTL_OFF + 64);
    if (use_bar) bar = xcd_barrier_post(((unsigned*)(GAS unsigned*)(F0.ws + WS_CTL)) + CW_BAR, (volatile LAS unsigned*)(F0.lds + LDSCTL_OFF + 64));

    for (int ph2 = lo * 2; ph2 < hi * 2; ++ph2) {
        const int ph = ph2 >> 1; if ((ph2 & 1) && ph != PROBE_DUP) continue;
        if (ph2 != lo * 2) xcd_barrier(bar);
        Frame F = F0;
        { int wv_ = F0.wave; asm volatile("" : "+s"(wv_)); int ln_ = (int)__builtin_amdgcn_mbcnt_hi(~0u, __builtin_amdgcn_mbcnt_lo(~0u, 0u)); asm volatile("" : "+v"(ln_));
          F.wave = wv_; F.lane = ln_; F.tid = wv_ * 64 + ln_; }
        { GAS unsigned char* w_ = F0.ws; GAS float* o_ = F0.out; int g_ = F0.G, v_ = F0.vcu; const __attribute__((address_space(4))) Args* a_ = F0.a; asm volatile("" : "+s"(w_), "+s"(o_), "+s"(g_), "+s"(v_), "+s"(a_)); F.ws = w_; F.out = o_; F.G = g_; F.vcu = v_; F.a = a_; }
        if (ph == PH_PRO) {
            p0_prologue(F);
        } else if (ph == PH_ATTN) {
            p2_attention(F);
        } else {
            const int ncall = (ph == PH_PROJ) ? 2 : 1;
            for (int c = 0; c < ncall; ++c) {
                pg8::Gemm g; int mode;
                if (ph == PH_PROJ) { if (c == 0) { g = pg8::Gemm{F_HB1, F_Win, DM, DM, T, INW, DM, F_HB2, HB_SPLIT / 256, 1}; mode = E_PROJ; } else { g = pg8::Gemm{F_MEMN, F_Wmkv, DM, DM, TM, 1024, DM, nullptr, 1 << 20, 1}; mode = E_MKV; } }
                else if (ph == PH_BR) { g = pg8::Gemm{F_OALL, F_Wbr, OALLW, OALLW, T, DM, OALLW, nullptr, 1 << 20, 3}; mode = E_BR; }
                else if (ph == PH_WO) { g = pg8::Gemm{F_GATES, F_Wo, GATEW, DM, T, DM, DM, nullptr, 1 << 20, 1}; mode = E_WO; }
                else if (ph == PH_FFI) { g = pg8::Gemm{F_X1B, F_Wfi, DM, DM, T, 2 * DFF, DM, nullptr, 1 << 20, 1}; mode = E_FFI; }
                else { g = pg8::Gemm{F_ACT, F_Wfo, DFF, DFF, T, DM, DFF, nullptr, 1 << 20, 1}; mode = E_FFO; }
                pg8::StaticOrder S; S.init(g.M, g.N, F.G, (int)blockIdx.x, (g.N > 4096) ? WGM_BIG : WGM_SMALL); S.nbr = g.nbr;
                EpiRT E{mode, &F, (PROBE_DUP == ph) && !(ph2 & 1)};
                pg8::gemm_phase<EpiRT>(F.lds, g, S, E, F.tid);
            }
            if (ph == PH_PROJ) { const int nmem = F.G > 16 ? 16 : 0;
                if ((int)blockIdx.x >= nmem) p0_convert_late(F, (int)blockIdx.x - nmem, F.G - nmem); }
        }
    }
}

extern "C" void kernel_launch(void* const* d_in, const int* in_sizes, int n_in, void* d_out, int out_size, void* d_ws, size_t ws_size, hipStream_t stream) {
    static int grid = 0;
    if (grid == 0) {
        if (n_in != 20 || in_sizes[0] != T * DM || out_size != T * DM || ws_size < WS_END) { fprintf(stderr, "kernel_launch: unexpected shapes (n_in %d in0 %d out %d ws %zu)\n", n_in, n_in > 0 ? in_sizes[0] : -1, out_size, ws_size); grid = -1; return; }
        int dev = 0, cus = 0, per_cu = 0;
        if (hipGetDevice(&dev) != hipSuccess || hipDeviceGetAttribute(&cus, hipDeviceAttributeMultiprocessorCount, dev) != hipSuccess) { grid = -1; return; }
        if (hipFuncSetAttribute((const void*)mk_fwd, hipFuncAttributeMaxDynamicSharedMemorySize, LDS_BYTES) != hipSuccess) { fprintf(stderr, "kernel_launch: hipFuncSetAttribute failed\n"); grid = -1; return; }
        if (hipOccupancyMaxActiveBlocksPerMultiprocessor(&per_cu, (const void*)mk_fwd, 512, LDS_BYTES) != hipSuccess || per_cu < 1) { fprintf(stderr, "kernel_launch: occupancy query says %d blocks per CU\n", per_cu); (void)hipGetLastError(); grid = -1; return; }
        grid = cus;
    }
    if (grid < 0) return;
    (void)hipMemsetAsync((char*)d_ws + WS_CTL, 0, CTL_ZERO_BYTES, stream);
    Args a{};
    for (int i = 0; i < 20; ++i) a.in[i] = (const float*)d_in[i];
    a.out = (float*)d_out; a.ws = (unsigned char*)d_ws;
    if (MK_N_LAUNCHES == 1) { a.ph_lo = 0; a.ph_hi = PH_COUNT; hipLaunchKernelGGL(mk_fwd, dim3(grid), dim3(512), LDS_BYTES, stream, a); }
    else for (int ph = 0; ph < PH_COUNT; ++ph) { a.ph_lo = ph; a.ph_hi = ph + 1; hipLaunchKernelGGL(mk_fwd, dim3(grid), dim3(512), LDS_BYTES, stream, a); }
}
```

Before: 2.068 ms.

## Fold mix gain into weights, fuse mem-KV tiles into projection GEMM, restructure epilogues

```diff
diff --git a/kernel.hip b/kernel.hip
--- a/kernel.hip
+++ b/kernel.hip
@@ -35,8 +35,8 @@
 constexpr float QSCALE = 0.08838834764831845f * LOG2E;
 
 constexpr size_t MiB = 1u << 20;
-constexpr size_t WS_CTL = 0, CTL_ZERO_BYTES = 1 * MiB;
-constexpr size_t WS_SSQ = 512 * 1024;
+constexpr size_t WS_CTL = 0, CTL_ZERO_BYTES = 128 * 1024;
+constexpr size_t WS_SSQ = 64 * 1024;
 constexpr size_t WS_ROPE = 1 * MiB;
 constexpr size_t WS_BIAS = 1 * MiB + 65536;
 constexpr size_t WS_LSE = 2 * MiB;
@@ -97,6 +97,7 @@
 #define F_w_ffn_out ((const float*)(const GAS float*)F.a->in[19])
 #define F_ctl   ((unsigned*)(GAS unsigned*)(F.ws + WS_CTL))
 #define F_ssq   ((float*)(GAS float*)(F.ws + WS_SSQ))
+#define F_rx    ((float*)(GAS float*)(F.ws + WS_CTL + 655360))
 #define F_rope  ((f32x2*)(GAS f32x2*)(F.ws + WS_ROPE))
 #define F_biasT ((float*)(GAS float*)(F.ws + WS_BIAS))
 #define F_lse   ((float*)(GAS float*)(F.ws + WS_LSE))
@@ -125,14 +126,14 @@
 __host__ __device__ __forceinline__ void stage_rc(int b, int& R, int& C) { const int st = b / 1024, sb = b % 1024, swz = sb ^ (((sb >> 9) & 1) << 5); R = (st >> 1) * 16 + swz / 64; C = (st & 1) * 32 + (swz % 64) / 2; }
 __host__ __device__ __forceinline__ int perm32(int rho) { const int n = rho >> 4, i = rho & 15; return 8 * (i >> 2) + 4 * n + (i & 3); }
 
-struct Unit { int pm, pn, br; };
-struct Gemm { const bf16_t* A; const bf16_t* Bt; int lda, ldb, M, N, K; const bf16_t* A2; int pm_split; int nbr; };
+struct Unit { int pm, pn; };
+struct Gemm { const bf16_t* A; const bf16_t* Bt; int lda, ldb, M, N, K; const bf16_t* A2; int pm_split; };
 struct StaticOrder {
-    int nM, nN, nwg, G, c, WGM, nbr;
-    __device__ void init(int M, int N, int G_, int c_, int wgm_) { nM = M / BM; nN = N / BM; nwg = nM * nN; G = G_; c = c_; WGM = wgm_; nbr = 1; }
+    int nM, nN, nwg, G, c, WGM, extra;
+    __device__ void init(int M, int N, int G_, int c_, int wgm_) { nM = M / BM; nN = N / BM; nwg = nM * nN; G = G_; c = c_; WGM = wgm_; extra = 0; }
     __device__ bool next(int i, Unit& u) const {
-        const int ti = (nbr == 3) ? i / 3 : i; u.br = i - ti * nbr;
-        const long L = (long)ti * G + c; if (L >= nwg) return false;
+        const long L = (long)i * G + c;
+        if (L >= nwg) { const long k = L - nwg; if (k >= extra) return false; u.pm = nM + (int)(k >> 2); u.pn = nN + (int)(k & 3); return true; }
         int wgid = (int)L; { const int q = nwg / NXCD, r = nwg % NXCD, xcd = wgid % NXCD, off = wgid / NXCD; wgid = (xcd < r ? xcd * (q + 1) : r * (q + 1) + (xcd - r) * q) + off; }
         const int nig = WGM * nN, gid = wgid / nig, fm = gid * WGM, gsz = (nM - fm) < WGM ? (nM - fm) : WGM;
         u.pm = fm + ((wgid % nig) % gsz); u.pn = (wgid % nig) / gsz; return true;
@@ -142,9 +143,7 @@
 template <class Epi>
 __device__ __forceinline__ void gemm_phase(LAS unsigned char* lds, const Gemm g, const StaticOrder& S, const Epi& E, const int tid) {
     const int wid = __builtin_amdgcn_readfirstlane(tid >> 6), lane = tid & 63, wr = wid >> 2, wc = wid & 3, fr = lane & 15, fq = lane >> 4;
-    const int K = g.K;
-#define PG8_K0(u_) ((g.nbr == 3) ? ((u_).br == 0 ? 0 : ((u_).br == 1 ? 4 : 16)) : 0)
-#define PG8_NT(u_) ((g.nbr == 3) ? ((u_).br == 0 ? 4 : ((u_).br == 1 ? 12 : 8)) : K / BK)
+    const int K = g.K, nt = K / BK;
     unsigned voffA, voffB;
     { int R, C; stage_rc(tid * 16, R, C); const int Rb = (R & ~31) + perm32(R & 31); voffA = (unsigned)(R * g.lda + C) * 2u; voffB = (unsigned)(Rb * g.ldb + C) * 2u; }
     const size_t rstep_voffA = (size_t)64 * g.lda * 2, rstep_voffB = (size_t)64 * g.ldb * 2;
@@ -179,8 +178,7 @@
                 for (int n = 0; n < 2; ++n) acc[a][b][m][n] = (f32x4){0.f, 0.f, 0.f, 0.f};
     bf16x8 At[4][2], B0[2][2], B1[2][2];
 #define PG8_AOF(pm_) ((pm_) < g.pm_split ? (const char*)g.A + (size_t)(pm_) * tstepA : (const char*)g.A2 + (size_t)((pm_) - g.pm_split) * tstepA)
-    int nt = PG8_NT(cur);
-    const char* cA = PG8_AOF(cur.pm) + (size_t)PG8_K0(cur) * kstep; const char* cB = (const char*)g.Bt + (size_t)cur.pn * tstepB + (size_t)PG8_K0(cur) * kstep;
+    const char* cA = PG8_AOF(cur.pm); const char* cB = (const char*)g.Bt + (size_t)cur.pn * tstepB;
     PG8_STAGE(PG8_SB(0, 0), cB, voffB); PG8_STAGE(PG8_SB(0, 1), cB + hstepB, voffB); PG8_STAGE(PG8_SA(0, 0), cA, voffA); PG8_STAGE(PG8_SA(0, 1), cA + hstepA, voffA);
     if (wr == 1) PG8_BAR;
     PG8_WAIT_V(2); PG8_BAR;
@@ -188,7 +186,7 @@
     PG8_WAIT_V(6); PG8_BAR;
     for (;;) {
         const bool has_next = S.next(ui + 1, nxt);
-        const char* nA = has_next ? PG8_AOF(nxt.pm) + (size_t)PG8_K0(nxt) * kstep : cA; const char* nB = has_next ? (const char*)g.Bt + (size_t)nxt.pn * tstepB + (size_t)PG8_K0(nxt) * kstep : cB;
+        const char* nA = has_next ? PG8_AOF(nxt.pm) : cA; const char* nB = has_next ? (const char*)g.Bt + (size_t)nxt.pn * tstepB : cB;
         for (int t = 0; t < nt; t += 2) {
             const bool last = (t == nt - 2);
             const char* a1 = cA + (size_t)(t + 1) * kstep;
@@ -215,7 +213,7 @@
                 for (int m = 0; m < 4; ++m)
 #pragma unroll
                     for (int n = 0; n < 2; ++n) acc[a][b][m][n] = (f32x4){0.f, 0.f, 0.f, 0.f};
-        cur = nxt; cA = nA; cB = nB; nt = PG8_NT(cur); ++ui;
+        cur = nxt; cA = nA; cB = nB; ++ui;
         if (wr == 1) PG8_BAR;
     }
     PG8_WAIT_V(0);
@@ -225,8 +223,6 @@
 #undef PG8_STAGE
 #undef PG8_STAGE_
 #undef PG8_AOF
-#undef PG8_K0
-#undef PG8_NT
 #undef PG8_LDA
 #undef PG8_LDB
 #undef PG8_MMA
@@ -248,7 +244,7 @@
 }
 struct EpiRT {
     int mode; const Frame* Fp; bool dry;
-    __device__ __forceinline__ bool hook_at(int kt) const { (void)kt; return false; }
+    __device__ __forceinline__ bool hook_at(int kt) const { return mode == E_BR && (kt == 4 || kt == 16); }
     __device__ __forceinline__ void hook(f32x4 (&acc)[2][2][4][2], const pg8::Unit& u, int kt, int wr, int wc, int fr, int fq) const {
         const Frame& F = *Fp;
         int ln_ = (int)__builtin_amdgcn_mbcnt_hi(~0u, __builtin_amdgcn_mbcnt_lo(~0u, 0u)); asm volatile("" : "+v"(ln_));
@@ -271,20 +267,28 @@
                     acc[ai][bj][m][0] *= r0; acc[ai][bj][m][1] *= r1; }
             asm volatile("" ::: "memory"); }
     }
-    __device__ __forceinline__ void operator()(const f32x4 (&acc)[2][2][4][2], const pg8::Unit& u, int wr, int wc, int fr0, int fq0) const {
+    __device__ __forceinline__ void operator()(const f32x4 (&acc)[2][2][4][2], const pg8::Unit& u0, int wr, int wc, int fr0, int fq0) const {
         const Frame& F = *Fp;
         int ln_ = (int)__builtin_amdgcn_mbcnt_hi(~0u, __builtin_amdgcn_mbcnt_lo(~0u, 0u)); asm volatile("" : "+v"(ln_));
         const int fr = ln_ & 15, fq = ln_ >> 4; (void)fr0; (void)fq0;
+        const bool mkvx = (mode == E_PROJ) && (u0.pm >= T / 256);
+        pg8::Unit u = u0; if (mkvx) { u.pm -= T / 256; u.pn -= INW / 256; }
+        const int md = mkvx ? (int)E_MKV : mode;
         const int rowb = u.pm * 256 + wr * 64 + fr, colb = u.pn * 256 + wc * 32 + 8 * fq;
-        if (mode == E_PROJ || mode == E_MKV) {
-            const bool gate = (mode == E_PROJ) && (u.pn >= 16);
+        if (md == E_PROJ || md == E_MKV) {
+            const bool gate = (md == E_PROJ) && (u.pn >= 16);
             bf16_t* base; int ld, c0; const float* gptr = nullptr; bool rope = false; float sc = 1.f;
-            if (mode == E_MKV) { base = F_MKV; ld = 1024; c0 = colb; if (u.pn < 2) gptr = F_g_kc; }
+            if (md == E_MKV) { base = F_MKV; ld = 1024; c0 = colb; if (u.pn < 2) gptr = F_g_kc; }
             else if (!gate) { base = F_QKV; ld = QKVW; c0 = colb; const int pn = u.pn;
                 if (pn < 3) { gptr = F_g_qa; sc = QSCALE; } else if (pn < 6) gptr = F_g_ka; else if (pn < 9) {} else if (pn < 12) { gptr = F_g_qb; rope = true; sc = QSCALE; }
                 else if (pn == 12) { gptr = F_g_kb; rope = true; } else if (pn == 13) {} else { gptr = F_g_qc; sc = QSCALE; } }
             else { base = F_GATES; ld = GATEW; c0 = colb - QKVW; }
             f32x4 g0 = {1.f, 1.f, 1.f, 1.f}, g1 = g0;
+            float rx[2][4];
+#pragma unroll
+            for (int ai = 0; ai < 2; ++ai)
+#pragma unroll
+                for (int m = 0; m < 4; ++m) rx[ai][m] = (md == E_PROJ) ? F_rx[rowb + ai * 128 + m * 16] : 1.0f;
             LAS float* P = (LAS float*)(F.lds + XCH_OFF);
             if (gptr) {
 #pragma unroll
@@ -303,74 +307,68 @@
             for (int ai = 0; ai < 2; ++ai)
 #pragma unroll
                 for (int m = 0; m < 4; ++m) { const int row = rowb + ai * 128 + m * 16; bf16_t* rowp = base + (size_t)row * ld + c0;
-                    f32x4 cs0 = {1.f, 0.f, 1.f, 0.f}, cs1 = cs0;
+                    f32x4 cs0 = {1.f, 0.f, 1.f, 0.f}, cs1 = cs0; const float rxv = rx[ai][m], nrl = -rxv * LOG2E;
                     if (rope) { const int s = row & (SEQ - 1), pos = (wc < 2) ? (s >> 6) : (s & 63); const float* rp = (const float*)(F_rope + pos * 32 + 16 * (wc & 1) + 4 * fq);
                         cs0 = *(const f32x4*)rp; cs1 = *(const f32x4*)(rp + 4); }
 #pragma unroll
                     for (int bj = 0; bj < 2; ++bj) { f32x4 v0 = acc[ai][bj][m][0], v1 = acc[ai][bj][m][1];
                         if (gate) {
 #pragma unroll
-                            for (int j = 0; j < 4; ++j) { v0[j] = sigmoidf_(v0[j]); v1[j] = sigmoidf_(v1[j]); } }
+                            for (int j = 0; j < 4; ++j) { v0[j] = __builtin_amdgcn_rcpf(1.0f + __builtin_amdgcn_exp2f(v0[j] * nrl)); v1[j] = __builtin_amdgcn_rcpf(1.0f + __builtin_amdgcn_exp2f(v1[j] * nrl)); } }
                         else if (gptr) { const f32x4 q = *(const LAS f32x4*)(P + (ai * 128 + wr * 64 + m * 16 + fr) * 8 + bj * 4);
-                            const float r = sc / sqrtf(((q[0] + q[1]) + (q[2] + q[3])) * (1.0f / HD) + EPS); v0 = v0 * g0 * r; v1 = v1 * g1 * r;
+                            const float r = sc * rxv / sqrtf(((q[0] + q[1]) + (q[2] + q[3])) * (rxv * rxv * (1.0f / HD)) + EPS); v0 = v0 * g0 * r; v1 = v1 * g1 * r;
                             if (rope) { f32x4 t0, t1;
                                 t0[0] = v0[0] * cs0[0] - v0[1] * cs0[1]; t0[1] = v0[0] * cs0[1] + v0[1] * cs0[0]; t0[2] = v0[2] * cs0[2] - v0[3] * cs0[3]; t0[3] = v0[2] * cs0[3] + v0[3] * cs0[2];
                                 t1[0] = v1[0] * cs1[0] - v1[1] * cs1[1]; t1[1] = v1[0] * cs1[1] + v1[1] * cs1[0]; t1[2] = v1[2] * cs1[2] - v1[3] * cs1[3]; t1[3] = v1[2] * cs1[3] + v1[3] * cs1[2];
                                 v0 = t0; v1 = t1; } }
+                        else { v0 = v0 * rxv; v1 = v1 * rxv; }
                         u32x4 w; w.x = cvtpk(v0[0], v0[1]); w.y = cvtpk(v0[2], v0[3]); w.z = cvtpk(v1[0], v1[1]); w.w = cvtpk(v1[2], v1[3]);
                         *(u32x4*)(rowp + bj * 128) = w; } }
         } else if (mode == E_BR) {
-            const int br = u.br;
-            const GAS char* gb_ = (const GAS char*)F_GATES + ((size_t)(u.pm * 256 + wr * 64) * GATEW + br * DM + u.pn * 256 + wc * 32) * 2;
-            GAS char* pb_ = (GAS char*)F_GATES + ((size_t)(u.pm * 256 + wr * 64) * GATEW + u.pn * 256 + wc * 32) * 2;
-            const unsigned gl_ = (unsigned)(fr * GATEW + 8 * fq) * 2u;
 #pragma unroll
             for (int ai = 0; ai < 2; ++ai) {
-                u32x4 gw[4][2], pw[4][2];
+                u32x4 gw[4][2];
 #pragma unroll
                 for (int m = 0; m < 4; ++m)
 #pragma unroll
-                    for (int bj = 0; bj < 2; ++bj) gw[m][bj] = *(const GAS u32x4*)(gb_ + ((size_t)(ai * 128 + m * 16) * GATEW + bj * 128) * 2 + gl_);
-                if (br > 0) {
-#pragma unroll
-                    for (int m = 0; m < 4; ++m)
-#pragma unroll
-                        for (int bj = 0; bj < 2; ++bj) pw[m][bj] = *(const GAS u32x4*)(pb_ + ((size_t)(ai * 128 + m * 16) * GATEW + bj * 128) * 2 + gl_);
-                } else {
-#pragma unroll
-                    for (int m = 0; m < 4; ++m)
-#pragma unroll
-                        for (int bj = 0; bj < 2; ++bj) pw[m][bj] = (u32x4){0u, 0u, 0u, 0u};
-                }
+                    for (int bj = 0; bj < 2; ++bj) gw[m][bj] = *(const u32x4*)(F_GATES + (size_t)(rowb + ai * 128 + m * 16) * GATEW + 2 * DM + colb + bj * 128);
 #pragma unroll
                 for (int m = 0; m < 4; ++m)
 #pragma unroll
-                    for (int bj = 0; bj < 2; ++bj) { const u32x4 g = gw[m][bj], p = pw[m][bj];
+                    for (int bj = 0; bj < 2; ++bj) { const u32x4 g = gw[m][bj];
                         const f32x4 g0 = {bf_lo(g.x), bf_hi(g.x), bf_lo(g.y), bf_hi(g.y)}, g1 = {bf_lo(g.z), bf_hi(g.z), bf_lo(g.w), bf_hi(g.w)};
-                        const f32x4 p0 = {bf_lo(p.x), bf_hi(p.x), bf_lo(p.y), bf_hi(p.y)}, p1 = {bf_lo(p.z), bf_hi(p.z), bf_lo(p.w), bf_hi(p.w)};
-                        const f32x4 v0 = acc[ai][bj][m][0] * g0 + p0, v1 = acc[ai][bj][m][1] * g1 + p1;
+                        const f32x4 v0 = acc[ai][bj][m][0] * g0, v1 = acc[ai][bj][m][1] * g1;
                         u32x4 w; w.x = cvtpk(v0[0], v0[1]); w.y = cvtpk(v0[2], v0[3]); w.z = cvtpk(v1[0], v1[1]); w.w = cvtpk(v1[2], v1[3]);
-                        *(GAS u32x4*)(pb_ + ((size_t)(ai * 128 + m * 16) * GATEW + bj * 128) * 2 + gl_) = w; }
+                        *(u32x4*)(F_GATES + (size_t)(rowb + ai * 128 + m * 16) * GATEW + colb + bj * 128) = w; }
                 asm volatile("" ::: "memory"); }
         } else if (mode == E_WO) {
+            const GAS char* xb_ = (const GAS char*)F_HB1 + ((size_t)(u.pm * 256 + wr * 64) * DM + u.pn * 256 + wc * 32) * 2;
+            const unsigned xl_ = (unsigned)(fr * DM + 8 * fq) * 2u;
+            LAS float* PW = (LAS float*)(F.lds + XCH_OFF);
+            u32x4 xa[2][4][2];
+#pragma unroll
+            for (int ai = 0; ai < 2; ++ai)
+#pragma unroll
+                for (int m = 0; m < 4; ++m)
+#pragma unroll
+                    for (int bj = 0; bj < 2; ++bj) xa[ai][m][bj] = *(const GAS u32x4*)(xb_ + ((size_t)(ai * 128 + m * 16) * DM + bj * 128) * 2 + xl_);
 #pragma unroll
             for (int ai = 0; ai < 2; ++ai) {
-                f32x4 xa[4][2][2];
-#pragma unroll
-                for (int m = 0; m < 4; ++m)
-#pragma unroll
-                    for (int bj = 0; bj < 2; ++bj) { const float* xp = F_x + (size_t)(rowb + ai * 128 + m * 16) * DM + colb + bj * 128; xa[m][bj][0] = *(const f32x4*)xp; xa[m][bj][1] = *(const f32x4*)(xp + 4); }
 #pragma unroll
                 for (int m = 0; m < 4; ++m) { const size_t row = (size_t)(rowb + ai * 128 + m * 16); float s = 0.f;
 #pragma unroll
-                    for (int bj = 0; bj < 2; ++bj) { const int c = colb + bj * 128;
-                        const f32x4 v0 = acc[ai][bj][m][0] + xa[m][bj][0], v1 = acc[ai][bj][m][1] + xa[m][bj][1];
+                    for (int bj = 0; bj < 2; ++bj) { const int c = colb + bj * 128; const u32x4 g = xa[ai][m][bj];
+                        const f32x4 x0 = {bf_lo(g.x), bf_hi(g.x), bf_lo(g.y), bf_hi(g.y)}, x1 = {bf_lo(g.z), bf_hi(g.z), bf_lo(g.w), bf_hi(g.w)};
+                        const f32x4 v0 = acc[ai][bj][m][0] + x0, v1 = acc[ai][bj][m][1] + x1;
                         u32x4 w; w.x = cvtpk(v0[0], v0[1]); w.y = cvtpk(v0[2], v0[3]); w.z = cvtpk(v1[0], v1[1]); w.w = cvtpk(v1[2], v1[3]);
                         *(u32x4*)(F_X1B + row * DM + c) = w;
                         s += (v0[0] * v0[0] + v0[1] * v0[1]) + (v0[2] * v0[2] + v0[3] * v0[3]) + (v1[0] * v1[0] + v1[1] * v1[1]) + (v1[2] * v1[2] + v1[3] * v1[3]); }
                     s = sum_fq(s);
-                    if (fq == 0 && !dry) atomicAdd(F_ssq + row, s); }
+                    if (fq == 0) PW[(ai * 128 + wr * 64 + m * 16 + fr) * 4 + wc] = s; }
                 asm volatile("" ::: "memory"); }
+            asm volatile("s_waitcnt lgkmcnt(0)" ::: "memory"); __builtin_amdgcn_s_barrier(); asm volatile("" ::: "memory");
+            { const int t_ = (int)__builtin_amdgcn_readfirstlane(wr * 4 + wc) * 64 + ln_;
+              if (t_ < 256 && !dry) { const f32x4 q = *(const LAS f32x4*)(PW + t_ * 4); atomicAdd(F_ssq + (size_t)(u.pm * 256 + t_), (q[0] + q[1]) + (q[2] + q[3])); } }
         } else if (mode == E_FFI) {
             float rr[2][4];
 #pragma unroll
@@ -381,12 +379,12 @@
             for (int ai = 0; ai < 2; ++ai)
 #pragma unroll
                 for (int m = 0; m < 4; ++m) { const size_t row = (size_t)(rowb + ai * 128 + m * 16);
-                    const float r = __builtin_amdgcn_rsqf(rr[ai][m] * (1.0f / DM) + EPS);
+                    const float r = __builtin_amdgcn_rsqf(rr[ai][m] * (1.0f / DM) + EPS), r2_ = r * r, nrl_ = -r * LOG2E;
                     f32x4 o[2];
 #pragma unroll
                     for (int n = 0; n < 2; ++n)
 #pragma unroll
-                        for (int j = 0; j < 4; ++j) { const float gt = acc[ai][0][m][n][j] * r, up = acc[ai][1][m][n][j] * r; o[n][j] = gt * sigmoidf_(gt) * up; }
+                        for (int j = 0; j < 4; ++j) { const float a_ = acc[ai][0][m][n][j]; o[n][j] = (a_ * acc[ai][1][m][n][j]) * r2_ * __builtin_amdgcn_rcpf(1.0f + __builtin_amdgcn_exp2f(a_ * nrl_)); }
                     u32x4 w; w.x = cvtpk(o[0][0], o[0][1]); w.y = cvtpk(o[0][2], o[0][3]); w.z = cvtpk(o[1][0], o[1][1]); w.w = cvtpk(o[1][2], o[1][3]);
                     *(u32x4*)(F_ACT + row * DFF + u.pn * 128 + wc * 32 + 8 * fq) = w; }
         } else {
@@ -463,10 +461,9 @@
             if (og + 1u == (tg + 1u) * nx) xb_add(&bar[XB_TOPGEN], 1u);
             else XB_SPIN(xb_ld(&bar[XB_TOPGEN]) == tg, bar);
             __builtin_amdgcn_fence(__ATOMIC_ACQUIRE, "agent");
-            xb_add(&bar[XB_XGEN(b.x)], 1u);
             asm volatile("s_waitcnt vmcnt(0)" ::: "memory");
         } else {
-            XB_SPIN(xb_ld(&bar[XB_XGEN(b.x)]) == gen, bar);
+            XB_SPIN(xb_ld(&bar[XB_TOPGEN]) == gen, bar);
             __builtin_amdgcn_fence(__ATOMIC_ACQUIRE, "agent");
             asm volatile("s_waitcnt vmcnt(0)" ::: "memory");
         }
@@ -480,7 +477,7 @@
 constexpr int TJ_A = (256 / 64) * (DM / 32), TJ_B = (768 / 64) * (DM / 32), TJ_C = (512 / 64) * (DM / 32), TJ_O = (DM / 64) * (DM / 32), TJ_FI = (DM / 64) * (2 * DFF / 32);
 constexpr int TJ_N1 = TJ_A + TJ_B + TJ_C + TJ_O + TJ_FI;
 __device__ __forceinline__ TJob tjob(const Frame& F, int list, int it) {
-    if (list == 0) { if (it < TJ_IN) return tjob_plain(F_w_in, INW, F_Win, DM, it); if (it < TJ_IN + TJ_MKV) return tjob_plain(F_w_mem_kv, 1024, F_Wmkv, DM, it - TJ_IN); return tjob_plain(F_w_ffn_out, DM, F_Wfo, DFF, it - TJ_IN - TJ_MKV); }
+    if (list == 0) { if (it < TJ_IN) { TJob j = tjob_plain(F_w_in, INW, F_Win, DM, it); j.gain = F_g_mix; return j; } if (it < TJ_IN + TJ_MKV) return tjob_plain(F_w_mem_kv, 1024, F_Wmkv, DM, it - TJ_IN); return tjob_plain(F_w_ffn_out, DM, F_Wfo, DFF, it - TJ_IN - TJ_MKV); }
     int r = it;
     if (r < TJ_A) return tjob_plain(F_w_br_a, DM, F_Wbr + O_A, OALLW, r); r -= TJ_A;
     if (r < TJ_B) return tjob_plain(F_w_br_b, DM, F_Wbr + O_B, OALLW, r); r -= TJ_B;
@@ -495,18 +492,15 @@
     for (int i = 0; i < 32; ++i) v[i] = __builtin_nontemporal_load(&p[(size_t)(2 * i) * j.N]);
 }
 __device__ __forceinline__ void tjob_store(const TJob& j, const float (&v)[32], LAS float* scr, int lane) {
-    if (j.gain) {
-#pragma unroll
-        for (int i = 0; i < 32; ++i) scr[(2 * i + (lane >> 5)) * 33 + (lane & 31)] = v[i] * j.gain[j.k0 + 2 * i + (lane >> 5)];
-    } else {
-#pragma unroll
-        for (int i = 0; i < 32; ++i) scr[(2 * i + (lane >> 5)) * 33 + (lane & 31)] = v[i];
-    }
+    const int c = lane & 7;
+    f32x4 ga = {1.f, 1.f, 1.f, 1.f}, gb = ga;
+    if (j.gain) { ga = *(const f32x4*)(j.gain + j.k0 + 8 * c); gb = *(const f32x4*)(j.gain + j.k0 + 8 * c + 4); }
+#pragma unroll
+    for (int i = 0; i < 32; ++i) scr[(2 * i + (lane >> 5)) * 33 + (lane & 31)] = v[i];
     LDS_WAIT(); asm volatile("" ::: "memory");
-    const int c = lane & 7;
 #pragma unroll
     for (int q = 0; q < 4; ++q) { const int n = (lane >> 3) + 8 * q; const LAS float* s = scr + (8 * c) * 33 + n;
-        u32x4 o; o.x = cvtpk(s[0 * 33], s[1 * 33]); o.y = cvtpk(s[2 * 33], s[3 * 33]); o.z = cvtpk(s[4 * 33], s[5 * 33]); o.w = cvtpk(s[6 * 33], s[7 * 33]);
+        u32x4 o; o.x = cvtpk(s[0 * 33] * ga[0], s[1 * 33] * ga[1]); o.y = cvtpk(s[2 * 33] * ga[2], s[3 * 33] * ga[3]); o.z = cvtpk(s[4 * 33] * gb[0], s[5 * 33] * gb[1]); o.w = cvtpk(s[6 * 33] * gb[2], s[7 * 33] * gb[3]);
         *(u32x4*)(j.dst + (size_t)(j.drow + n) * j.ldk + j.k0 + 8 * c) = o; }
     LDS_WAIT(); asm volatile("" ::: "memory");
 }
@@ -522,6 +516,16 @@
         tjob_store(jb, vb, scr, F.lane); if (!ha) break; it += NGW;
     }
 }
+__device__ __forceinline__ void raw_row_to_bf16(const float* xrow, bf16_t* orow, float* rout, int lane) {
+    const f32x4* xr = (const f32x4*)xrow + lane; u32x2* o8 = (u32x2*)orow + lane; float s = 0.f;
+    f32x4 v[8];
+#pragma unroll
+    for (int j = 0; j < 8; ++j) v[j] = __builtin_nontemporal_load(&xr[64 * j]);
+#pragma unroll
+    for (int j = 0; j < 8; ++j) { s += (v[j].x * v[j].x + v[j].y * v[j].y) + (v[j].z * v[j].z + v[j].w * v[j].w); u32x2 w; w.x = cvtpk(v[j].x, v[j].y); w.y = cvtpk(v[j].z, v[j].w); o8[64 * j] = w; }
+    const float r = 1.0f / sqrtf(wave_sum(s) * (1.0f / DM) + EPS);
+    if (lane == 0) *rout = r;
+}
 __device__ __forceinline__ void rms_row_to_bf16(const float* xrow, const float* g, bf16_t* orow, int lane) {
     const f32x4* xr = (const f32x4*)xrow + lane; const f32x4* gr = (const f32x4*)g + lane;
     f32x4 v[8]; float s = 0.f;
@@ -544,20 +548,21 @@
 __device__ __forceinline__ void p0_prologue(const Frame& F) {
     const int gw = F.vcu * 8 + F.wave, NGW = F.G * 8;
     tjob_run(F, 0, TJ_N0, gw, NGW);
-    for (int m = gw; m < T + TM; m += NGW) {
-        if (m < T) rms_row_to_bf16(F_x + (size_t)m * DM, F_g_mix, (m < HB_SPLIT ? F_HB1 + (size_t)m * DM : F_HB2 + (size_t)(m - HB_SPLIT) * DM), F.lane);
+    for (int m = NGW - 1 - gw; m < T + TM; m += NGW) {
+        if (m < T) raw_row_to_bf16(F_x + (size_t)m * DM, (m < HB_SPLIT ? F_HB1 + (size_t)m * DM : F_HB2 + (size_t)(m - HB_SPLIT) * DM), F_rx + m, F.lane);
         else rms_row_to_bf16(F_mem + (size_t)(m - T) * DM, F_g_mem, F_MEMN + (size_t)(m - T) * DM, F.lane);
     }
     const int gt = (F.vcu * 512 + F.tid), NGT = F.G * 512;
     for (int i = gt; i < 64 * 32; i += NGT) { const int p = i >> 5, fi = i & 31;
-        double inv = 1.0; for (int q = 0; q < fi; ++q) inv *= 0.74989420933245582;
-        const double ang = (double)p * inv;
-        const int kq = (int)(ang * 0.63661977236758134 + 0.5); const double r = ang - (double)kq * 1.5707963267948966, r2 = r * r;
-        double sn = 1.0, cs = 1.0;
-        for (int q = 10; q >= 1; --q) { sn = 1.0 - sn * r2 / (double)((2 * q) * (2 * q + 1)); cs = 1.0 - cs * r2 / (double)((2 * q - 1) * (2 * q)); }
-        sn *= r;
-        const int qd = kq & 3; const double c = qd == 0 ? cs : (qd == 1 ? -sn : (qd == 2 ? -cs : sn)), s = qd == 0 ? sn : (qd == 1 ? cs : (qd == 2 ? -sn : -cs));
-        F_rope[i] = (f32x2){(float)c, (float)s}; }
+        const float inv = __builtin_amdgcn_exp2f(-(float)fi * (13.287712379549449f / 32.0f));
+        const float ang = (float)p * inv;
+        const float kf = __builtin_rintf(ang * 0.63661977236758134f); const int kq = (int)kf;
+        float r = __builtin_fmaf(-kf, 1.5707963705062866f, ang); r = __builtin_fmaf(-kf, -4.37113883e-8f, r);
+        const float r2 = r * r;
+        const float sn = r * (1.0f - r2 * (1.0f / 6.0f) * (1.0f - r2 * (1.0f / 20.0f) * (1.0f - r2 * (1.0f / 42.0f) * (1.0f - r2 * (1.0f / 72.0f) * (1.0f - r2 * (1.0f / 110.0f))))));
+        const float cs = 1.0f - r2 * 0.5f * (1.0f - r2 * (1.0f / 12.0f) * (1.0f - r2 * (1.0f / 30.0f) * (1.0f - r2 * (1.0f / 56.0f) * (1.0f - r2 * (1.0f / 90.0f) * (1.0f - r2 * (1.0f / 132.0f))))));
+        const int qd = kq & 3; const float c = qd == 0 ? cs : (qd == 1 ? -sn : (qd == 2 ? -cs : sn)), sv = qd == 0 ? sn : (qd == 1 ? cs : (qd == 2 ? -sn : -cs));
+        F_rope[i] = (f32x2){c, sv}; }
     for (int i = gt; i < 6 * 160; i += NGT) { const int hh = i / 160, idx = i % 160; const int g = hh >> 1; const int dil = g == 0 ? 1 : (g == 1 ? 4 : 16);
         float v = 0.f; if (idx <= 128) v = F_rel_bias[t5_bucket((idx - 64) * dil) * 6 + hh] * LOG2E; F_biasT[i] = v; }
 }
@@ -856,15 +861,15 @@
         } else if (ph == PH_ATTN) {
             p2_attention(F);
         } else {
-            const int ncall = (ph == PH_PROJ) ? 2 : 1;
+            const int ncall = 1;
             for (int c = 0; c < ncall; ++c) {
                 pg8::Gemm g; int mode;
-                if (ph == PH_PROJ) { if (c == 0) { g = pg8::Gemm{F_HB1, F_Win, DM, DM, T, INW, DM, F_HB2, HB_SPLIT / 256, 1}; mode = E_PROJ; } else { g = pg8::Gemm{F_MEMN, F_Wmkv, DM, DM, TM, 1024, DM, nullptr, 1 << 20, 1}; mode = E_MKV; } }
-                else if (ph == PH_BR) { g = pg8::Gemm{F_OALL, F_Wbr, OALLW, OALLW, T, DM, OALLW, nullptr, 1 << 20, 3}; mode = E_BR; }
-                else if (ph == PH_WO) { g = pg8::Gemm{F_GATES, F_Wo, GATEW, DM, T, DM, DM, nullptr, 1 << 20, 1}; mode = E_WO; }
-                else if (ph == PH_FFI) { g = pg8::Gemm{F_X1B, F_Wfi, DM, DM, T, 2 * DFF, DM, nullptr, 1 << 20, 1}; mode = E_FFI; }
-                else { g = pg8::Gemm{F_ACT, F_Wfo, DFF, DFF, T, DM, DFF, nullptr, 1 << 20, 1}; mode = E_FFO; }
-                pg8::StaticOrder S; S.init(g.M, g.N, F.G, (int)blockIdx.x, (g.N > 4096) ? WGM_BIG : WGM_SMALL); S.nbr = g.nbr;
+                if (ph == PH_PROJ) { g = pg8::Gemm{F_HB1, F_Win, DM, DM, T, INW, DM, F_MEMN, T / 256}; mode = E_PROJ; }
+                else if (ph == PH_BR) { g = pg8::Gemm{F_OALL, F_Wbr, OALLW, OALLW, T, DM, OALLW, nullptr, 1 << 20}; mode = E_BR; }
+                else if (ph == PH_WO) { g = pg8::Gemm{F_GATES, F_Wo, GATEW, DM, T, DM, DM, nullptr, 1 << 20}; mode = E_WO; }
+                else if (ph == PH_FFI) { g = pg8::Gemm{F_X1B, F_Wfi, DM, DM, T, 2 * DFF, DM, nullptr, 1 << 20}; mode = E_FFI; }
+                else { g = pg8::Gemm{F_ACT, F_Wfo, DFF, DFF, T, DM, DFF, nullptr, 1 << 20}; mode = E_FFO; }
+                pg8::StaticOrder S; S.init(g.M, g.N, F.G, (int)blockIdx.x, (g.N > 4096) ? WGM_BIG : WGM_SMALL); S.extra = (ph == PH_PROJ) ? 16 : 0;
                 EpiRT E{mode, &F, (PROBE_DUP == ph) && !(ph2 & 1)};
                 pg8::gemm_phase<EpiRT>(F.lds, g, S, E, F.tid);
             }
```

Result: no change. 2.037 ms, median of 3 (-1.5%).
